# Optimization experiments

Hardware: AMD Instinct MI355X
Metric: run time of the kernel (lower is better)

## Reference

```python
"""Two post-norm layers of a bidirectional hybrid diffusion / flow-matching backbone over latent tokens.

Each layer: adaLN-modulated macaron half-step SwiGLU FFN -> parallel token mixing
(bidirectional Mamba-2 SSD | bidirectional mLSTM | bidirectional GLA) merged by per-channel
sigmoid gates and one output projection -> second macaron half-step SwiGLU FFN, every sub-layer
closed by DeepNorm post-LayerNorm  x <- LN(alpha*x + gate*f(x)).
Context tokens run through the same weights (modulated by c_ctx); the latent scans of every
direction start from that direction's final context state.

Inputs:  x (BATCH, SEQ, D_MODEL), c (BATCH, D_MODEL), ctx (BATCH, CTX_LEN, D_MODEL), c_ctx (D_MODEL,),
         per-layer weights stacked on a leading DEPTH axis.
Output:  latent stream (BATCH, SEQ, D_MODEL).
"""
import math
import functools
import jax
import jax.numpy as jnp
from jax import lax
import numpy as np

D_MODEL = 2048
BATCH = 4
SEQ = 4096
DEPTH = 2

GRID_W = 64
CTX_LEN = 256
CHUNK = 64
CONV_K = 3
N_MOD = 9
N_BRANCH = 3
D_FF = 11 * D_MODEL // 4
SSD_HEAD_DIM = 64
SSD_INNER = D_MODEL // 2
SSD_HEADS = SSD_INNER // SSD_HEAD_DIM
SSD_GROUPS = 4
SSD_HPG = SSD_HEADS // SSD_GROUPS
SSD_STATE = 64
SSD_XBC = SSD_INNER + 2 * SSD_GROUPS * SSD_STATE
ML_WIDTH = D_MODEL // 4
ML_HEADS = 4
ML_HEAD_DIM = ML_WIDTH // ML_HEADS
GLA_WIDTH = D_MODEL // 4
GLA_HEADS = 4
GLA_DV = GLA_WIDTH // GLA_HEADS
GLA_KEY_WIDTH = GLA_WIDTH // 2
GLA_DK = GLA_KEY_WIDTH // GLA_HEADS
GLA_RANK = 16
GLA_TAU = 16.0
DEEPNORM_ALPHA = (2 * DEPTH) ** 0.25
DEEPNORM_BETA = (8 * DEPTH) ** -0.25
EPS = 1e-5
IN_SIZES = (SSD_INNER, SSD_XBC, 2 * SSD_HEADS,
            ML_WIDTH, ML_WIDTH, ML_WIDTH, ML_WIDTH, 4 * ML_HEADS,
            GLA_KEY_WIDTH, GLA_KEY_WIDTH, GLA_WIDTH, GLA_WIDTH, 2 * GLA_RANK,
            N_BRANCH * D_MODEL)
IN_TOTAL = sum(IN_SIZES)


def _split(t, sizes):
    idx = [int(s) for s in np.cumsum(sizes)[:-1]]
    return jnp.split(t, idx, axis=-1)


def _chunks(t):
    return t.reshape(t.shape[0], t.shape[1] // CHUNK, CHUNK, *t.shape[2:])


def _causal_mask():
    return jnp.tril(jnp.ones((CHUNK, CHUNK), dtype=bool))


def layer_norm(x, g, b):
    xf = x.astype(jnp.float32)
    mu = jnp.mean(xf, axis=-1, keepdims=True)
    var = jnp.mean(jnp.square(xf - mu), axis=-1, keepdims=True)
    return ((xf - mu) * lax.rsqrt(var + EPS)).astype(x.dtype) * g + b


def group_norm(y, w, groups, center):
    shp = y.shape
    yf = y.astype(jnp.float32).reshape(*shp[:-1], groups, shp[-1] // groups)
    if center:
        yf = yf - jnp.mean(yf, axis=-1, keepdims=True)
    yf = yf * lax.rsqrt(jnp.mean(jnp.square(yf), axis=-1, keepdims=True) + EPS)
    return yf.reshape(shp).astype(y.dtype) * w


def swiglu(u, w_in, w_out):
    a, g = jnp.split(u @ w_in, 2, axis=-1)
    return (jax.nn.silu(g) * a) @ w_out


def short_conv(u, uc, w, b):
    bsz, T, ch = u.shape
    rows = T // GRID_W
    grid = u.reshape(bsz, rows, GRID_W, ch)
    y = lax.conv_general_dilated(grid, w[:, :, None, :], window_strides=(1, 1), padding='SAME',
                                 dimension_numbers=('NHWC', 'HWIO', 'NHWC'), feature_group_count=ch)
    yc = lax.conv_general_dilated(uc, w[1][:, None, :], window_strides=(1,), padding='SAME',
                                  dimension_numbers=('NWC', 'WIO', 'NWC'), feature_group_count=ch)
    return y.reshape(bsz, T, ch) + b, yc + b


def ssd_chunked(x, dt, bm, cm, state, need_out, a):
    out_dtype = x.dtype
    bsz, T = x.shape[:2]
    x, dt, bm, cm = (_chunks(t.astype(jnp.float32)) for t in (x, dt, bm, cm))
    acum = jnp.cumsum(dt * a, axis=2)
    a_end = acum[:, :, -1]
    w_end = jnp.exp(a_end[:, :, None] - acum) * dt
    s_loc = jnp.einsum('bclgn,bclgh,bclghp->bcghpn', bm, w_end, x)

    def step(h, inp):
        dec, s = inp
        return h * jnp.exp(dec)[..., None, None] + s, h

    h_fin, h_in = lax.scan(step, state, (jnp.moveaxis(a_end, 1, 0), jnp.moveaxis(s_loc, 1, 0)))
    if not need_out:
        return None, h_fin
    h_in = jnp.moveaxis(h_in, 0, 1)
    seg = acum[:, :, :, None] - acum[:, :, None, :]
    decay = jnp.exp(jnp.where(_causal_mask()[:, :, None, None], seg, -jnp.inf))
    cb = jnp.einsum('bclgn,bcsgn->bclsg', cm, bm)
    y = jnp.einsum('bclsg,bclsgh,bcsgh,bcsghp->bclghp', cb, decay, dt, x)
    y = y + jnp.einsum('bclgn,bcghpn,bclgh->bclghp', cm, h_in, jnp.exp(acum))
    return y.reshape(bsz, T, *y.shape[3:]).astype(out_dtype), h_fin


def mlstm_chunked(q, k, v, i_pre, f_pre, state, need_out):
    out_dtype = v.dtype
    bsz, T = v.shape[:2]
    q, k, v, ig, fg = (_chunks(t.astype(jnp.float32)) for t in (q, k, v, i_pre, f_pre))
    q = q * (ML_HEAD_DIM ** -0.5)
    b = jnp.cumsum(jax.nn.log_sigmoid(fg), axis=2)
    b_end = b[:, :, -1]
    a = b_end[:, :, None] - b + ig
    m_loc = jnp.max(a, axis=2)
    w = jnp.exp(a - m_loc[:, :, None])
    c_loc = jnp.einsum('bcjh,bcjhv,bcjhk->bchvk', w, v, k)
    n_loc = jnp.einsum('bcjh,bcjhk->bchk', w, k)

    def step(carry, inp):
        c_st, n_st, m_st = carry
        be, ml, cl, nl = inp
        m_new = jnp.maximum(be + m_st, ml)
        f_old = jnp.exp(be + m_st - m_new)
        f_new = jnp.exp(ml - m_new)
        new = (f_old[..., None, None] * c_st + f_new[..., None, None] * cl,
               f_old[..., None] * n_st + f_new[..., None] * nl,
               m_new)
        return new, carry

    fin, ent = lax.scan(step, state, tuple(jnp.moveaxis(t, 1, 0) for t in (b_end, m_loc, c_loc, n_loc)))
    if not need_out:
        return None, fin
    c_in, n_in, m_in = (jnp.moveaxis(t, 0, 1) for t in ent)
    dmat = b[:, :, :, None, :] - b[:, :, None, :, :] + ig[:, :, None, :, :]
    dmat = jnp.where(_causal_mask()[:, :, None], dmat, -jnp.inf)
    g = b + m_in[:, :, None, :]
    m_t = jnp.maximum(jnp.max(dmat, axis=3), g)
    s = jnp.exp(dmat - m_t[:, :, :, None, :]) * jnp.einsum('bcthk,bcjhk->bctjh', q, k)
    g_w = jnp.exp(g - m_t)
    num = jnp.einsum('bctjh,bcjhv->bcthv', s, v) + g_w[..., None] * jnp.einsum('bcthk,bchvk->bcthv', q, c_in)
    den = jnp.sum(s, axis=3) + g_w * jnp.einsum('bcthk,bchk->bcth', q, n_in)
    h = num / jnp.maximum(jnp.abs(den), jnp.exp(-m_t))[..., None]
    return h.reshape(bsz, T, *h.shape[3:]).astype(out_dtype), fin


def gla_chunked(q, k, v, log_a, state, need_out):
    out_dtype = v.dtype
    bsz, T = v.shape[:2]
    q, k, v, log_a = (_chunks(t.astype(jnp.float32)) for t in (q, k, v, log_a))
    q = q * (GLA_DK ** -0.5)
    b = jnp.cumsum(log_a, axis=2)
    b_end = b[:, :, -1]
    s_loc = jnp.einsum('bcjhk,bcjhv->bchkv', k * jnp.exp(b_end[:, :, None] - b), v)

    def step(s_st, inp):
        be, sl = inp
        return jnp.exp(be)[..., None] * s_st + sl, s_st

    s_fin, s_in = lax.scan(step, state, (jnp.moveaxis(b_end, 1, 0), jnp.moveaxis(s_loc, 1, 0)))
    if not need_out:
        return None, s_fin
    s_in = jnp.moveaxis(s_in, 0, 1)
    q_d = q * jnp.exp(b)
    k_d = k * jnp.exp(-b)
    att = jnp.where(_causal_mask(), jnp.einsum('bcthk,bcjhk->bchtj', q_d, k_d), 0.0)
    o = jnp.einsum('bchtj,bcjhv->bcthv', att, v) + jnp.einsum('bcthk,bchkv->bcthv', q_d, s_in)
    return o.reshape(bsz, T, *o.shape[3:]).astype(out_dtype), s_fin


def bidirectional(fn_f, fn_b, ctx_f, lat_f, ctx_b, lat_b, state0, need_ctx_out):
    rev = lambda ts: tuple(jnp.flip(t, axis=1) for t in ts)
    yc_f, s_f = fn_f(*ctx_f, state0, need_ctx_out)
    yl_f, _ = fn_f(*lat_f, s_f, True)
    yc_b, s_b = fn_b(*rev(ctx_b), state0, need_ctx_out)
    yl_b, _ = fn_b(*rev(lat_b), s_b, True)
    y_lat = yl_f + jnp.flip(yl_b, axis=1)
    y_ctx = (yc_f + jnp.flip(yc_b, axis=1)) if need_ctx_out else None
    return y_lat, y_ctx


def ssd_branch(lat, ctx, need_ctx_out, conv_w, conv_b, dt_bias, a_log, d_skip, norm_w, w_br):
    (z, xbc, dt), (zc, xbcc, dtc) = lat, ctx
    xbc, xbcc = short_conv(xbc, xbcc, conv_w, conv_b)

    def prep(t_xbc, t_dt):
        bsz, T = t_xbc.shape[:2]
        xs, bm, cm = _split(jax.nn.silu(t_xbc), (SSD_INNER, SSD_GROUPS * SSD_STATE, SSD_GROUPS * SSD_STATE))
        dts = jax.nn.softplus(t_dt.reshape(bsz, T, 2, SSD_GROUPS, SSD_HPG).astype(jnp.float32)
                              + dt_bias.reshape(2, SSD_GROUPS, SSD_HPG).astype(jnp.float32))
        return (xs.reshape(bsz, T, SSD_GROUPS, SSD_HPG, SSD_HEAD_DIM),
                bm.reshape(bsz, T, SSD_GROUPS, SSD_STATE),
                cm.reshape(bsz, T, SSD_GROUPS, SSD_STATE),
                dts[:, :, 0], dts[:, :, 1])

    xs, bm, cm, dt_f, dt_b = prep(xbc, dt)
    xsc, bmc, cmc, dtc_f, dtc_b = prep(xbcc, dtc)
    a = -jnp.exp(a_log.astype(jnp.float32)).reshape(2, SSD_GROUPS, SSD_HPG)
    state0 = jnp.zeros((xs.shape[0], SSD_GROUPS, SSD_HPG, SSD_HEAD_DIM, SSD_STATE), jnp.float32)
    y, yc = bidirectional(functools.partial(ssd_chunked, a=a[0]), functools.partial(ssd_chunked, a=a[1]),
                          (xsc, dtc_f, bmc, cmc), (xs, dt_f, bm, cm),
                          (xsc, dtc_b, bmc, cmc), (xs, dt_b, bm, cm), state0, need_ctx_out)

    def finish(yy, xx, zz):
        yy = (yy + d_skip.reshape(SSD_GROUPS, SSD_HPG, 1) * xx).reshape(zz.shape)
        return group_norm(yy * jax.nn.silu(zz), norm_w, SSD_GROUPS, False) @ w_br

    return finish(y, xs, z), (finish(yc, xsc, zc) if need_ctx_out else None)


def mlstm_branch(lat, ctx, need_ctx_out, conv_w, conv_b, gate_b, norm_w, w_br):
    (q, k, v, o, g), (qc, kc, vc, oc, gc) = lat, ctx
    qk, qkc = short_conv(jnp.concatenate([q, k], axis=-1), jnp.concatenate([qc, kc], axis=-1), conv_w, conv_b)

    def prep(t_qk, t_v, t_g):
        bsz, T = t_v.shape[:2]
        hq, hk = jnp.split(jax.nn.silu(t_qk), 2, axis=-1)
        hd = (bsz, T, ML_HEADS, ML_HEAD_DIM)
        gates = t_g.reshape(bsz, T, 2, 2, ML_HEADS) + gate_b
        return hq.reshape(hd), hk.reshape(hd), t_v.reshape(hd), gates

    hq, hk, hv, gt = prep(qk, v, g)
    hqc, hkc, hvc, gtc = prep(qkc, vc, gc)
    bsz = hq.shape[0]
    state0 = (jnp.zeros((bsz, ML_HEADS, ML_HEAD_DIM, ML_HEAD_DIM), jnp.float32),
              jnp.zeros((bsz, ML_HEADS, ML_HEAD_DIM), jnp.float32),
              jnp.zeros((bsz, ML_HEADS), jnp.float32))
    y, yc = bidirectional(mlstm_chunked, mlstm_chunked,
                          (hqc, hkc, hvc, gtc[:, :, 0, 0], gtc[:, :, 0, 1]),
                          (hq, hk, hv, gt[:, :, 0, 0], gt[:, :, 0, 1]),
                          (hqc, hkc, hvc, gtc[:, :, 1, 0], gtc[:, :, 1, 1]),
                          (hq, hk, hv, gt[:, :, 1, 0], gt[:, :, 1, 1]), state0, need_ctx_out)

    def finish(hh, oo):
        hh = jax.nn.sigmoid(oo) * hh.reshape(oo.shape)
        return group_norm(hh, norm_w, ML_HEADS, True) @ w_br

    return finish(y, o), (finish(yc, oc) if need_ctx_out else None)


def gla_branch(lat, ctx, need_ctx_out, w2, b2, norm_w, w_br):
    (q, k, v, r, lr), (qc, kc, vc, rc, lrc) = lat, ctx

    def prep(tq, tk, tv, tlr):
        bsz, T = tq.shape[:2]
        kd = (bsz, T, GLA_HEADS, GLA_DK)
        lr2 = tlr.reshape(bsz, T, 2, GLA_RANK)
        log_a = [(jax.nn.log_sigmoid((lr2[:, :, d] @ w2[d] + b2[d]).astype(jnp.float32)) / GLA_TAU).reshape(kd)
                 for d in range(2)]
        return tq.reshape(kd), tk.reshape(kd), tv.reshape(bsz, T, GLA_HEADS, GLA_DV), log_a[0], log_a[1]

    gq, gk, gv, la_f, la_b = prep(q, k, v, lr)
    gqc, gkc, gvc, lac_f, lac_b = prep(qc, kc, vc, lrc)
    state0 = jnp.zeros((gq.shape[0], GLA_HEADS, GLA_DK, GLA_DV), jnp.float32)
    y, yc = bidirectional(gla_chunked, gla_chunked,
                          (gqc, gkc, gvc, lac_f), (gq, gk, gv, la_f),
                          (gqc, gkc, gvc, lac_b), (gq, gk, gv, la_b), state0, need_ctx_out)

    def finish(oo, rr):
        return (group_norm(oo.reshape(rr.shape), norm_w, GLA_HEADS, True) * jax.nn.silu(rr)) @ w_br

    return finish(y, r), (finish(yc, rc) if need_ctx_out else None)


def _merge(b_ssd, b_ml, b_gla, gate_pre, merge_b, w_out):
    g = jax.nn.sigmoid(gate_pre.reshape(*gate_pre.shape[:-1], N_BRANCH, D_MODEL) + merge_b)
    return (g[..., 0, :] * b_ssd + g[..., 1, :] * b_ml + g[..., 2, :] * b_gla) @ w_out


def token_mixer(u, uc, need_ctx_out, w_in, merge_b, ssd_conv_w, ssd_conv_b, ssd_dt_bias, ssd_a_log, ssd_d,
                ssd_norm_w, ml_conv_w, ml_conv_b, ml_gate_b, ml_norm_w, gla_w2, gla_b2, gla_norm_w,
                w_br_ssd, w_br_ml, w_br_gla, w_out):
    pl = _split(u @ w_in, IN_SIZES)
    pc = _split(uc @ w_in, IN_SIZES)
    s_lat, s_ctx = ssd_branch(pl[0:3], pc[0:3], need_ctx_out, ssd_conv_w, ssd_conv_b, ssd_dt_bias,
                              ssd_a_log, ssd_d, ssd_norm_w, w_br_ssd)
    m_lat, m_ctx = mlstm_branch(pl[3:8], pc[3:8], need_ctx_out, ml_conv_w, ml_conv_b, ml_gate_b,
                                ml_norm_w, w_br_ml)
    g_lat, g_ctx = gla_branch(pl[8:13], pc[8:13], need_ctx_out, gla_w2, gla_b2, gla_norm_w, w_br_gla)
    y = _merge(s_lat, m_lat, g_lat, pl[13], merge_b, w_out)
    yc = _merge(s_ctx, m_ctx, g_ctx, pc[13], merge_b, w_out) if need_ctx_out else None
    return y, yc


def _sub_in(h, m, k):
    return h * (1.0 + m[3 * k + 1]) + m[3 * k]


def _sub_out(h, y, m, k, g, b):
    return layer_norm(DEEPNORM_ALPHA * h + m[3 * k + 2] * y, g, b)


def setup_inputs(seed: int = 0) -> dict:
    key = jax.random.key(seed)
    ks = list(jax.random.split(key, 32))

    def nrm(i, shape, scale):
        return jax.random.normal(ks[i], shape, jnp.float32) * scale

    D, L = D_MODEL, DEPTH
    u_dt = jax.random.uniform(ks[30], (L, 2, SSD_HEADS), jnp.float32)
    dt0 = jnp.exp(u_dt * (math.log(0.1) - math.log(0.001)) + math.log(0.001))
    f_bias = jnp.stack([jnp.zeros((ML_HEADS,), jnp.float32), jnp.linspace(3.0, 6.0, ML_HEADS, dtype=jnp.float32)])
    return {
        'x': nrm(0, (BATCH, SEQ, D), 1.0),
        'c': nrm(1, (BATCH, D), 1.0),
        'ctx': nrm(2, (BATCH, CTX_LEN, D), 1.0),
        'c_ctx': nrm(3, (D,), 1.0),
        'w_mod': nrm(4, (L, D, N_MOD * D), 0.5 * D ** -0.5),
        'b_mod': nrm(5, (L, N_MOD * D), 0.02),
        'ln_g': 1.0 + nrm(6, (L, 3, D), 0.02),
        'ln_b': nrm(7, (L, 3, D), 0.02),
        'ffn_w_in': nrm(8, (L, 2, D, 2 * D_FF), D ** -0.5),
        'ffn_w_out': nrm(9, (L, 2, D_FF, D), DEEPNORM_BETA * D_FF ** -0.5),
        'w_in': nrm(10, (L, D, IN_TOTAL), D ** -0.5),
        'merge_b': nrm(11, (L, N_BRANCH, D), 0.02),
        'ssd_conv_w': nrm(12, (L, CONV_K, CONV_K, SSD_XBC), 1.0 / CONV_K),
        'ssd_conv_b': nrm(13, (L, SSD_XBC), 0.02),
        'ssd_dt_bias': dt0 + jnp.log(-jnp.expm1(-dt0)),
        'ssd_a_log': jnp.log(jax.random.uniform(ks[14], (L, 2, SSD_HEADS), jnp.float32, 1.0, 16.0)),
        'ssd_d': 1.0 + nrm(15, (L, SSD_HEADS), 0.1),
        'ssd_norm_w': 1.0 + nrm(16, (L, SSD_INNER), 0.02),
        'ml_conv_w': nrm(17, (L, CONV_K, CONV_K, 2 * ML_WIDTH), 1.0 / CONV_K),
        'ml_conv_b': nrm(18, (L, 2 * ML_WIDTH), 0.02),
        'ml_gate_b': nrm(19, (L, 2, 2, ML_HEADS), 0.1) + f_bias,
        'ml_norm_w': 1.0 + nrm(20, (L, ML_WIDTH), 0.02),
        'gla_w2': nrm(21, (L, 2, GLA_RANK, GLA_KEY_WIDTH), GLA_RANK ** -0.5),
        'gla_b2': nrm(22, (L, 2, GLA_KEY_WIDTH), 0.1),
        'gla_norm_w': 1.0 + nrm(23, (L, GLA_WIDTH), 0.02),
        'w_br_ssd': nrm(24, (L, SSD_INNER, D), DEEPNORM_BETA * SSD_INNER ** -0.5),
        'w_br_ml': nrm(25, (L, ML_WIDTH, D), DEEPNORM_BETA * ML_WIDTH ** -0.5),
        'w_br_gla': nrm(26, (L, GLA_WIDTH, D), DEEPNORM_BETA * GLA_WIDTH ** -0.5),
        'w_out': nrm(27, (L, D, D), DEEPNORM_BETA * D ** -0.5),
    }


def reference(x, c, ctx, c_ctx, w_mod, b_mod, ln_g, ln_b, ffn_w_in, ffn_w_out, w_in, merge_b,
              ssd_conv_w, ssd_conv_b, ssd_dt_bias, ssd_a_log, ssd_d, ssd_norm_w,
              ml_conv_w, ml_conv_b, ml_gate_b, ml_norm_w, gla_w2, gla_b2, gla_norm_w,
              w_br_ssd, w_br_ml, w_br_gla, w_out):
    h, hc = x, ctx
    for l in range(DEPTH):
        need_ctx_out = l < DEPTH - 1
        m_lat = jnp.moveaxis((jax.nn.silu(c) @ w_mod[l] + b_mod[l]).reshape(-1, N_MOD, D_MODEL), 1, 0)[:, :, None, :]
        m_ctx = (jax.nn.silu(c_ctx) @ w_mod[l] + b_mod[l]).reshape(N_MOD, D_MODEL)
        h = _sub_out(h, 0.5 * swiglu(_sub_in(h, m_lat, 0), ffn_w_in[l, 0], ffn_w_out[l, 0]), m_lat, 0, ln_g[l, 0], ln_b[l, 0])
        hc = _sub_out(hc, 0.5 * swiglu(_sub_in(hc, m_ctx, 0), ffn_w_in[l, 0], ffn_w_out[l, 0]), m_ctx, 0, ln_g[l, 0], ln_b[l, 0])
        y, yc = token_mixer(_sub_in(h, m_lat, 1), _sub_in(hc, m_ctx, 1), need_ctx_out, w_in[l], merge_b[l],
                            ssd_conv_w[l], ssd_conv_b[l], ssd_dt_bias[l], ssd_a_log[l], ssd_d[l], ssd_norm_w[l],
                            ml_conv_w[l], ml_conv_b[l], ml_gate_b[l], ml_norm_w[l],
                            gla_w2[l], gla_b2[l], gla_norm_w[l], w_br_ssd[l], w_br_ml[l], w_br_gla[l], w_out[l])
        h = _sub_out(h, y, m_lat, 1, ln_g[l, 1], ln_b[l, 1])
        h = _sub_out(h, 0.5 * swiglu(_sub_in(h, m_lat, 2), ffn_w_in[l, 1], ffn_w_out[l, 1]), m_lat, 2, ln_g[l, 2], ln_b[l, 2])
        if need_ctx_out:
            hc = _sub_out(hc, yc, m_ctx, 1, ln_g[l, 1], ln_b[l, 1])
            hc = _sub_out(hc, 0.5 * swiglu(_sub_in(hc, m_ctx, 2), ffn_w_in[l, 1], ffn_w_out[l, 1]), m_ctx, 2, ln_g[l, 2], ln_b[l, 2])
    return h
```

## Files before the change

### kernel.hip

```cpp
#include <hip/hip_runtime.h>
#include <cstdio>
#include <cstdint>

#ifndef MK_PER_PHASE
#define MK_PER_PHASE 0
#endif
#ifndef PROBE
#define PROBE 0
#endif

namespace pg8 {
#define PG8_LAS __attribute__((address_space(3)))
typedef unsigned short bf16_t;
typedef short bf16x8 __attribute__((ext_vector_type(8)));
typedef float f32x4 __attribute__((ext_vector_type(4)));
typedef unsigned u32x4 __attribute__((ext_vector_type(4)));
constexpr int BM = 256, BK = 64, HALF = 128, HTB = HALF * BK * 2, STAGE_BYTES = 8 * HTB, NXCD = 8, WGM = 8;

__host__ __device__ __forceinline__ int lds_byte(int r, int c) { const int st = (r >> 4) * 2 + (c >> 5), rr = r & 15, cc = c & 31, ob = rr * 64 + cc * 2; return st * 1024 + (ob ^ (((ob >> 9) & 1) << 5)); }
__host__ __device__ __forceinline__ void stage_rc(int b, int& R, int& C) { const int st = b / 1024, sb = b % 1024, swz = sb ^ (((sb >> 9) & 1) << 5); R = (st >> 1) * 16 + swz / 64; C = (st & 1) * 32 + (swz % 64) / 2; }
__host__ __device__ __forceinline__ int perm32(int rho) { const int n = rho >> 4, i = rho & 15; return 8 * (i >> 2) + 4 * n + (i & 3); }

struct Unit { int pm, pn; };
struct Gemm { const bf16_t* A; const bf16_t* Bt; int M, N, K, lda, ldb; };

struct StaticOrder {
    int nM, nN, nwg, G, c;
    __host__ __device__ void init(int M, int N, int G_, int c_) { nM = M / BM; nN = N / BM; nwg = nM * nN; G = G_; c = c_; }
    __host__ __device__ bool next(int i, Unit& u) const {
        const long L = (long)i * G + c; if (L >= nwg) return false;
        int wgid = (int)L; { const int q = nwg / NXCD, r = nwg % NXCD, xcd = wgid % NXCD, off = wgid / NXCD; wgid = (xcd < r ? xcd * (q + 1) : r * (q + 1) + (xcd - r) * q) + off; }
        const int nig = WGM * nN, gid = wgid / nig, fm = gid * WGM, gsz = (nM - fm) < WGM ? (nM - fm) : WGM;
        u.pm = fm + ((wgid % nig) % gsz); u.pn = (wgid % nig) / gsz; return true;
    }
    __device__ __forceinline__ void a_ready(const Unit&) const {}
    __device__ __forceinline__ void done(const Unit&) const {}
};

__device__ __forceinline__ unsigned cvt_pk_bf16(float lo, float hi) { unsigned r; asm volatile("v_cvt_pk_bf16_f32 %0, %1, %2" : "=v"(r) : "v"(lo), "v"(hi)); return r; }
__device__ __forceinline__ float bf_lo(unsigned w) { return __uint_as_float(w << 16); }
__device__ __forceinline__ float bf_hi(unsigned w) { return __uint_as_float(w & 0xffff0000u); }
__device__ __forceinline__ float fsigmoid(float x) { return __builtin_amdgcn_rcpf(1.0f + __expf(-x)); }

struct EpiBf16 {
    static constexpr bool PERM = true, AFTER_DRAIN = false;
    bf16_t* O; int ldc;
    __device__ __forceinline__ void operator()(const f32x4 (&acc)[2][2][4][2], const Unit& u, int wr, int wc, int fr, int fq) const {
        const int row0 = u.pm * BM + wr * 64 + fr, col0 = u.pn * BM + wc * 32 + 8 * fq;
#pragma unroll
        for (int ai = 0; ai < 2; ++ai)
#pragma unroll
            for (int m = 0; m < 4; ++m) { bf16_t* rowp = O + (size_t)(row0 + ai * HALF + m * 16) * ldc + col0;
#pragma unroll
                for (int bj = 0; bj < 2; ++bj) { const f32x4 v0 = acc[ai][bj][m][0], v1 = acc[ai][bj][m][1];
                    u32x4 w; w.x = cvt_pk_bf16(v0[0], v0[1]); w.y = cvt_pk_bf16(v0[2], v0[3]); w.z = cvt_pk_bf16(v1[0], v1[1]); w.w = cvt_pk_bf16(v1[2], v1[3]);
                    *(u32x4*)(rowp + bj * HALF) = w; } }
    }
};
struct EpiSwiGLU {
    static constexpr bool PERM = true, AFTER_DRAIN = false;
    bf16_t* O; int ldc;
    __device__ __forceinline__ void operator()(const f32x4 (&acc)[2][2][4][2], const Unit& u, int wr, int wc, int fr, int fq) const {
        const int row0 = u.pm * BM + wr * 64 + fr, col0 = u.pn * HALF + wc * 32 + 8 * fq;
#pragma unroll
        for (int ai = 0; ai < 2; ++ai)
#pragma unroll
            for (int m = 0; m < 4; ++m) { bf16_t* rowp = O + (size_t)(row0 + ai * HALF + m * 16) * ldc + col0;
                float o[8];
#pragma unroll
                for (int n = 0; n < 2; ++n)
#pragma unroll
                    for (int j = 0; j < 4; ++j) { const float a = acc[ai][0][m][n][j], g = acc[ai][1][m][n][j]; o[n * 4 + j] = a * g * fsigmoid(g); }
                u32x4 w; w.x = cvt_pk_bf16(o[0], o[1]); w.y = cvt_pk_bf16(o[2], o[3]); w.z = cvt_pk_bf16(o[4], o[5]); w.w = cvt_pk_bf16(o[6], o[7]);
                *(u32x4*)rowp = w; }
    }
};
struct EpiInProj {
    static constexpr bool PERM = true, AFTER_DRAIN = false;
    bf16_t* P; int ldp; float* PN; int nwide_tiles;
    __device__ __forceinline__ void operator()(const f32x4 (&acc)[2][2][4][2], const Unit& u, int wr, int wc, int fr, int fq) const {
        const int row0 = u.pm * BM + wr * 64 + fr;
        if (u.pn < nwide_tiles) {
            const int col0 = u.pn * BM + wc * 32 + 8 * fq;
#pragma unroll
            for (int ai = 0; ai < 2; ++ai)
#pragma unroll
                for (int m = 0; m < 4; ++m) { bf16_t* rowp = P + (size_t)(row0 + ai * HALF + m * 16) * ldp + col0;
#pragma unroll
                    for (int bj = 0; bj < 2; ++bj) { const f32x4 v0 = acc[ai][bj][m][0], v1 = acc[ai][bj][m][1];
                        u32x4 w; w.x = cvt_pk_bf16(v0[0], v0[1]); w.y = cvt_pk_bf16(v0[2], v0[3]); w.z = cvt_pk_bf16(v1[0], v1[1]); w.w = cvt_pk_bf16(v1[2], v1[3]);
                        *(u32x4*)(rowp + bj * HALF) = w; } }
        } else {
            const int col0 = wc * 32 + 8 * fq;
#pragma unroll
            for (int ai = 0; ai < 2; ++ai)
#pragma unroll
                for (int m = 0; m < 4; ++m) { float* rowp = PN + (size_t)(row0 + ai * HALF + m * 16) * 256 + col0;
#pragma unroll
                    for (int bj = 0; bj < 2; ++bj) { *(f32x4*)(rowp + bj * HALF) = acc[ai][bj][m][0]; *(f32x4*)(rowp + bj * HALF + 4) = acc[ai][bj][m][1]; } }
        }
    }
};
template <int STAGE> struct EpiBranch {
    static constexpr bool PERM = true, AFTER_DRAIN = false;
    const bf16_t* G; int ldg; const float* mb; float* MACC; bf16_t* MRG; int ldc;
    __device__ __forceinline__ void operator()(const f32x4 (&acc)[2][2][4][2], const Unit& u, int wr, int wc, int fr, int fq) const {
        const int row0 = u.pm * BM + wr * 64 + fr, col0 = u.pn * BM + wc * 32 + 8 * fq;
#pragma unroll
        for (int ai = 0; ai < 2; ++ai)
#pragma unroll
            for (int m = 0; m < 4; ++m) { const size_t row = (size_t)(row0 + ai * HALF + m * 16);
#pragma unroll
                for (int bj = 0; bj < 2; ++bj) { const int col = col0 + bj * HALF;
                    const u32x4 gw = *(const u32x4*)(G + row * ldg + col); const f32x4 b0 = *(const f32x4*)(mb + col), b1 = *(const f32x4*)(mb + col + 4);
                    f32x4 g0, g1;
                    g0[0] = fsigmoid(bf_lo(gw.x) + b0[0]); g0[1] = fsigmoid(bf_hi(gw.x) + b0[1]); g0[2] = fsigmoid(bf_lo(gw.y) + b0[2]); g0[3] = fsigmoid(bf_hi(gw.y) + b0[3]);
                    g1[0] = fsigmoid(bf_lo(gw.z) + b1[0]); g1[1] = fsigmoid(bf_hi(gw.z) + b1[1]); g1[2] = fsigmoid(bf_lo(gw.w) + b1[2]); g1[3] = fsigmoid(bf_hi(gw.w) + b1[3]);
                    f32x4 v0 = g0 * acc[ai][bj][m][0], v1 = g1 * acc[ai][bj][m][1];
                    float* mp = MACC + row * ldc + col;
                    if (STAGE >= 1) { v0 += *(const f32x4*)mp; v1 += *(const f32x4*)(mp + 4); }
                    if (STAGE <= 1) { *(f32x4*)mp = v0; *(f32x4*)(mp + 4) = v1; }
                    else { u32x4 w; w.x = cvt_pk_bf16(v0[0], v0[1]); w.y = cvt_pk_bf16(v0[2], v0[3]); w.z = cvt_pk_bf16(v1[0], v1[1]); w.w = cvt_pk_bf16(v1[2], v1[3]);
                        *(u32x4*)(MRG + row * ldc + col) = w; } } }
    }
};

template <class Epi, class Sched, bool ALIGN_EPI = false, bool SP2 = false>
__device__ __forceinline__ void gemm_phase(PG8_LAS unsigned char* lds, const Gemm g, const Sched& S, const Epi& E) {
    int tid_ = threadIdx.x; asm volatile("" : "+v"(tid_));
    const int tid = tid_, wid = __builtin_amdgcn_readfirstlane(tid >> 6), lane = tid & 63, wr = wid >> 2, wc = wid & 3, fr = lane & 15, fq = lane >> 4;
    const int K = g.K, nt = K / BK;
    unsigned voffA[2], voffB[2];
#pragma unroll
    for (int i = 0; i < 2; ++i) { int R, C; stage_rc(tid * 16 + i * 8192, R, C); const int Rb = Epi::PERM ? ((R & ~31) + perm32(R & 31)) : R;
        voffA[i] = (unsigned)(R * g.lda + C) * 2u; voffB[i] = (unsigned)(Rb * g.ldb + C) * 2u; }
    const size_t kstep = (size_t)(BK * 2);
    const size_t hstepA = (size_t)HALF * g.lda * 2, hstepB = (size_t)HALF * g.ldb * 2;
    const size_t tstepA = 2 * hstepA, tstepB = 2 * hstepB;
    const unsigned ldsw = (unsigned)wid * 1024u;
    const int aoff = lds_byte(wr * 64 + fr, fq * 8), boff = lds_byte(wc * 32 + fr, fq * 8);
#define PG8_SA(b, h) (((b) * 2 + (h)) * HTB)
#define PG8_SB(b, h) ((4 + (b) * 2 + (h)) * HTB)
#define PG8_STAGE(bufoff, gbase, voff) do { _Pragma("unroll") for (int _i = 0; _i < 2; ++_i) \
        __builtin_amdgcn_global_load_lds((const unsigned*)((const char*)(gbase) + (voff)[_i]), (PG8_LAS unsigned*)(lds + (bufoff) + ldsw + _i * 8192), 16, 0, 0); } while (0)
#define PG8_LDA(dst, b, h) do { _Pragma("unroll") for (int m = 0; m < 4; ++m) _Pragma("unroll") for (int k = 0; k < 2; ++k) dst[m][k] = *(const PG8_LAS bf16x8*)(lds + PG8_SA(b, h) + aoff + m * 2048 + k * 1024); } while (0)
#define PG8_LDB(dst, b, h) do { _Pragma("unroll") for (int n = 0; n < 2; ++n) _Pragma("unroll") for (int k = 0; k < 2; ++k) dst[n][k] = *(const PG8_LAS bf16x8*)(lds + PG8_SB(b, h) + boff + n * 2048 + k * 1024); } while (0)
#define PG8_MMA(ai, bj, At, Bt) do { __builtin_amdgcn_s_setprio(1); _Pragma("unroll") for (int m = 0; m < 4; ++m) _Pragma("unroll") for (int n = 0; n < 2; ++n) _Pragma("unroll") for (int k = 0; k < 2; ++k) \
        acc[ai][bj][m][n] = __builtin_amdgcn_mfma_f32_16x16x32_bf16(Bt[n][k], At[m][k], acc[ai][bj][m][n], 0, 0, 0); __builtin_amdgcn_s_setprio(0); } while (0)
#define PG8_WAIT_V(n) asm volatile("s_waitcnt vmcnt(" #n ")" ::: "memory")
#define PG8_WAIT_L(n) asm volatile("s_waitcnt lgkmcnt(" #n ")" ::: "memory")
#define PG8_BAR __builtin_amdgcn_s_barrier()
#define PG8_SCHED __builtin_amdgcn_sched_barrier(0)
    Unit cur, nxt; int ui = 0;
    if (!S.next(0, cur)) return;
    f32x4 acc[2][2][4][2];
#pragma unroll
    for (int a = 0; a < 2; ++a)
#pragma unroll
        for (int b = 0; b < 2; ++b)
#pragma unroll
            for (int m = 0; m < 4; ++m)
#pragma unroll
                for (int n = 0; n < 2; ++n) acc[a][b][m][n] = (f32x4){0.f, 0.f, 0.f, 0.f};
    bf16x8 At[4][2], B0[2][2], B1[2][2];
    const char* cA = (const char*)g.A + (size_t)cur.pm * tstepA; const char* cB = (const char*)g.Bt + (size_t)cur.pn * tstepB;
    S.a_ready(cur);
    if constexpr (SP2) {
        PG8_STAGE(PG8_SB(0, 0), cB, voffB); PG8_STAGE(PG8_SB(0, 1), cB + hstepB, voffB); PG8_STAGE(PG8_SA(0, 0), cA, voffA); PG8_STAGE(PG8_SA(0, 1), cA + hstepA, voffA);
        if (wr == 1) PG8_BAR;
        PG8_WAIT_V(2); PG8_BAR;
        PG8_STAGE(PG8_SB(1, 0), cB + kstep, voffB); PG8_STAGE(PG8_SA(1, 0), cA + kstep, voffA); PG8_STAGE(PG8_SB(1, 1), cB + hstepB + kstep, voffB);
        PG8_WAIT_V(6); PG8_BAR;
    } else {
        PG8_STAGE(PG8_SB(0, 0), cB, voffB); PG8_STAGE(PG8_SA(0, 0), cA, voffA); PG8_STAGE(PG8_SB(0, 1), cB + hstepB, voffB); PG8_STAGE(PG8_SA(0, 1), cA + hstepA, voffA);
        if (wr == 1) PG8_BAR;
        PG8_WAIT_V(4); PG8_BAR;
        PG8_STAGE(PG8_SB(1, 0), cB + kstep, voffB); PG8_STAGE(PG8_SA(1, 0), cA + kstep, voffA); PG8_STAGE(PG8_SB(1, 1), cB + hstepB + kstep, voffB);
        PG8_WAIT_V(6); PG8_BAR;
    }
    for (;;) {
        const bool has_next = S.next(ui + 1, nxt);
        const char* nA = has_next ? (const char*)g.A + (size_t)nxt.pm * tstepA : cA; const char* nB = has_next ? (const char*)g.Bt + (size_t)nxt.pn * tstepB : cB;
        for (int t = 0; t < nt; t += 2) {
            const bool last = (t == nt - 2);
            const char* a1 = cA + (size_t)(t + 1) * kstep;
            const char* a2 = last ? nA : cA + (size_t)(t + 2) * kstep; const char* b2 = last ? nB : cB + (size_t)(t + 2) * kstep;
            const char* a3 = a2 + kstep; const char* b3 = b2 + kstep;
            if (last && has_next) S.a_ready(nxt);
            if constexpr (SP2) {
            PG8_LDB(B0, 0, 0); PG8_LDB(B1, 0, 1); PG8_SCHED; PG8_LDA(At, 0, 0); PG8_STAGE(PG8_SA(1, 1), a1 + hstepA, voffA);
            PG8_WAIT_V(8); PG8_WAIT_L(0); PG8_BAR; PG8_MMA(0, 0, At, B0); PG8_MMA(0, 1, At, B1); PG8_BAR; PG8_SCHED;
            PG8_LDA(At, 0, 1); PG8_STAGE(PG8_SB(0, 0), b2, voffB); PG8_STAGE(PG8_SB(0, 1), b2 + hstepB, voffB); PG8_STAGE(PG8_SA(0, 0), a2, voffA);
            PG8_WAIT_V(8); PG8_WAIT_L(0); PG8_BAR; PG8_MMA(1, 0, At, B0); PG8_MMA(1, 1, At, B1); PG8_BAR; PG8_SCHED;
            PG8_LDB(B0, 1, 0); PG8_LDB(B1, 1, 1); PG8_SCHED; PG8_LDA(At, 1, 0); PG8_STAGE(PG8_SA(0, 1), a2 + hstepA, voffA);
            PG8_WAIT_V(8); PG8_WAIT_L(0); PG8_BAR; PG8_MMA(0, 0, At, B0); PG8_MMA(0, 1, At, B1); PG8_BAR; PG8_SCHED;
            PG8_LDA(At, 1, 1); PG8_STAGE(PG8_SB(1, 0), b3, voffB); PG8_STAGE(PG8_SB(1, 1), b3 + hstepB, voffB); PG8_STAGE(PG8_SA(1, 0), a3, voffA);
            PG8_WAIT_V(8); PG8_WAIT_L(0); PG8_BAR; PG8_MMA(1, 0, At, B0); PG8_MMA(1, 1, At, B1); PG8_BAR; PG8_SCHED;
            } else {
            PG8_LDB(B0, 0, 0); PG8_SCHED; PG8_LDA(At, 0, 0); PG8_STAGE(PG8_SA(1, 1), a1 + hstepA, voffA);
            PG8_WAIT_L(8); PG8_BAR; PG8_WAIT_L(0); PG8_MMA(0, 0, At, B0); PG8_BAR; PG8_SCHED;
            PG8_LDB(B1, 0, 1); PG8_STAGE(PG8_SB(0, 0), b2, voffB);
            PG8_BAR; PG8_WAIT_L(0); PG8_MMA(0, 1, At, B1); PG8_BAR;
            PG8_LDA(At, 0, 1); PG8_STAGE(PG8_SA(0, 0), a2, voffA);
            PG8_BAR; PG8_WAIT_L(0); PG8_MMA(1, 0, At, B0); PG8_BAR; PG8_SCHED;
            PG8_STAGE(PG8_SB(0, 1), b2 + hstepB, voffB);
            PG8_WAIT_V(6); PG8_BAR; PG8_MMA(1, 1, At, B1); PG8_BAR;
            PG8_LDB(B0, 1, 0); PG8_SCHED; PG8_LDA(At, 1, 0); PG8_STAGE(PG8_SA(0, 1), a2 + hstepA, voffA);
            PG8_WAIT_L(8); PG8_BAR; PG8_WAIT_L(0); PG8_MMA(0, 0, At, B0); PG8_BAR; PG8_SCHED;
            PG8_LDB(B1, 1, 1); PG8_STAGE(PG8_SB(1, 0), b3, voffB);
            PG8_BAR; PG8_WAIT_L(0); PG8_MMA(0, 1, At, B1); PG8_BAR;
            PG8_LDA(At, 1, 1); PG8_STAGE(PG8_SA(1, 0), a3, voffA);
            PG8_BAR; PG8_WAIT_L(0); PG8_MMA(1, 0, At, B0); PG8_BAR; PG8_SCHED;
            PG8_STAGE(PG8_SB(1, 1), b3 + hstepB, voffB);
            PG8_WAIT_V(6); PG8_BAR; PG8_MMA(1, 1, At, B1); PG8_BAR;
            }
        }
        if constexpr (ALIGN_EPI) { if (wr == 0) PG8_BAR; }
        if constexpr (!Epi::AFTER_DRAIN) { E(acc, cur, wr, wc, fr, fq); S.done(cur); }
        if (!has_next) break;
#pragma unroll
        for (int a = 0; a < 2; ++a)
#pragma unroll
            for (int b = 0; b < 2; ++b)
#pragma unroll
                for (int m = 0; m < 4; ++m)
#pragma unroll
                    for (int n = 0; n < 2; ++n) acc[a][b][m][n] = (f32x4){0.f, 0.f, 0.f, 0.f};
        cur = nxt; cA = nA; cB = nB; ++ui;
        if constexpr (ALIGN_EPI) { if (wr == 1) PG8_BAR; }
    }
    PG8_WAIT_V(0);
    if constexpr (!ALIGN_EPI) { if (wr == 0) PG8_BAR; }
    PG8_BAR;
#undef PG8_SA
#undef PG8_SB
#undef PG8_STAGE
#undef PG8_LDA
#undef PG8_LDB
#undef PG8_MMA
#undef PG8_WAIT_V
#undef PG8_WAIT_L
#undef PG8_BAR
#undef PG8_SCHED
}
}

#define PG8_SP2 true
#define PG8_ALIGN true

constexpr int NWAVES = 8;
constexpr int D = 2048, NB = 4, SEQ = 4096, CTXL = 256, DEPTH = 2;
constexpr int ML = NB * SEQ, MC = NB * CTXL, M = ML + MC;
constexpr int DFF = 5632, NFF = 2 * DFF, NMOD = 9 * D;
constexpr int NSRC = 12368, NWIDE = 12288, NIN = 12544;
constexpr int CVW = 2560;
constexpr float EPS = 1e-5f, ALPHA = 1.4142135623730951f;
constexpr int PC_Z = 0, PC_XBC = 1024, PC_MQ = 2560, PC_MV = 3584, PC_MO = 4096, PC_GQ = 4608, PC_GK = 4864, PC_GV = 5120, PC_GR = 5632, PC_GATE = 6144;

constexpr size_t MiB = 1u << 20;
constexpr size_t WS_CTL = 0, CTL_ZERO_BYTES = 1 * MiB;
constexpr size_t WS_MOD = 1 * MiB;
constexpr size_t WS_WB = 2 * MiB;
constexpr size_t WB_FIN = 0, WB_FOUT = WB_FIN + 2 * (size_t)NFF * D * 2, WB_WIN = WB_FOUT + 2 * (size_t)D * DFF * 2, WB_BRS = WB_WIN + (size_t)NIN * D * 2,
                 WB_BRM = WB_BRS + (size_t)D * 1024 * 2, WB_BRG = WB_BRM + (size_t)D * 512 * 2, WB_OUT = WB_BRG + (size_t)D * 512 * 2, WB_END = WB_OUT + (size_t)D * D * 2;
static_assert(WB_END <= 200 * MiB, "weights region");
constexpr size_t WS_H = 202 * MiB;
constexpr size_t WS_U = 338 * MiB;
constexpr size_t WS_Y = 406 * MiB;
constexpr size_t WS_BIG = 474 * MiB;
constexpr size_t WS_PN = 882 * MiB;
constexpr size_t WS_CV = 899 * MiB;
constexpr size_t WS_DT = 984 * MiB;
constexpr size_t WS_DA = WS_DT + (size_t)M * 32 * 4;
constexpr size_t WS_MLG = 989 * MiB;
constexpr size_t WS_DEN = WS_MLG + (size_t)M * 16 * 4;
constexpr size_t WS_GD = 991 * MiB;
constexpr size_t WS_YS = 1025 * MiB;
constexpr size_t WS_END = 1297 * MiB;
static_assert(WS_H + (size_t)M * D * 4 <= WS_U && WS_U + (size_t)M * D * 2 <= WS_Y && WS_Y + (size_t)M * D * 2 <= WS_BIG && WS_BIG + (size_t)M * NWIDE * 2 <= WS_PN &&
              WS_PN + (size_t)M * 256 * 4 <= WS_CV && WS_CV + (size_t)M * CVW * 2 <= WS_DT && WS_DA + (size_t)M * 32 * 4 <= WS_MLG && WS_DEN + 2 * (size_t)M * 4 * 4 <= WS_GD &&
              WS_GD + (size_t)M * 512 * 4 <= WS_YS && WS_YS + 2 * (size_t)M * D * 4 <= WS_END, "d_ws map");
constexpr int CW_BAR = 4096;

constexpr int RING_OFF = 0, RING_BYTES = 131072;
constexpr int LDSCTL_OFF = RING_BYTES, MISC_OFF = LDSCTL_OFF + 320;
constexpr int LDS_BYTES = 147456;

#define GAS __attribute__((address_space(1)))
#define LAS __attribute__((address_space(3)))
typedef unsigned short bf16;
typedef unsigned v4u __attribute__((ext_vector_type(4)));
typedef unsigned v2u __attribute__((ext_vector_type(2)));
typedef float f32x4 __attribute__((ext_vector_type(4)));
#define LDS_WAIT() asm volatile("s_waitcnt lgkmcnt(0)" ::: "memory")
#define VM_WAIT() asm volatile("s_waitcnt vmcnt(0)" ::: "memory")
__device__ __forceinline__ unsigned f2bf(float f) { unsigned u = __builtin_bit_cast(unsigned, f); return (u + 0x7fffu + ((u >> 16) & 1u)) >> 16; }
__device__ __forceinline__ unsigned pk2(float lo, float hi) { return f2bf(lo) | (f2bf(hi) << 16); }
__device__ __forceinline__ float bflo(unsigned w) { return __uint_as_float(w << 16); }
__device__ __forceinline__ float bfhi(unsigned w) { return __uint_as_float(w & 0xffff0000u); }
__device__ __forceinline__ float silu_f(float x) { return x / (1.0f + __expf(-x)); }
__device__ __forceinline__ float sigm_f(float x) { return 1.0f / (1.0f + __expf(-x)); }
__device__ __forceinline__ float softplus_f(float x) { return fmaxf(x, 0.f) + log1pf(__expf(-fabsf(x))); }

#define XB_TMO      128
#define XB_XCNT(j)  (256  + 64 * (j))
#define XB_XSUB(j)  (1280 + 64 * (j))
#define XB_XGEN(j)  (2304 + 64 * (j))
#define XB_TOP      3328
#define XB_TOPGEN   3392
#define XCD_BAR_WORDS 3456
#define XB_SPIN_CAP (1u << 18)
__device__ __forceinline__ unsigned xb_ld(unsigned* p)              { return __hip_atomic_load(p, __ATOMIC_RELAXED, __HIP_MEMORY_SCOPE_AGENT); }
__device__ __forceinline__ unsigned xb_add(unsigned* p, unsigned v) { return __hip_atomic_fetch_add(p, v, __ATOMIC_RELAXED, __HIP_MEMORY_SCOPE_AGENT); }
__device__ __forceinline__ unsigned xb_xcc_id() { return (unsigned)__builtin_amdgcn_s_getreg((3 << 11) | 20) & 0xFu; }
#define XB_SPIN(cond, bar) do { unsigned _sp = 0; while (cond) { __builtin_amdgcn_s_sleep(1); \
    if ((++_sp & 255u) == 0u) { if (xb_ld(&(bar)[XB_TMO])) break; if (_sp > XB_SPIN_CAP) { atomicAdd(&(bar)[XB_TMO], 1u); break; } } } } while (0)
struct XcdBarrier { unsigned* bar; unsigned x; volatile LAS unsigned* st; };
__device__ __forceinline__ XcdBarrier xcd_barrier_post(unsigned* bar, volatile LAS unsigned* st) {
    XcdBarrier b; b.bar = bar; b.x = xb_xcc_id(); b.st = st;
    if (threadIdx.x == 0) (void)xb_add(&bar[XB_XCNT(b.x)], 1u);
    return b;
}
__device__ __forceinline__ void xcd_barrier_complete(unsigned* bar, unsigned x, unsigned& nloc, unsigned& nx) {
    const unsigned G = gridDim.x * gridDim.y * gridDim.z;
    unsigned sum, cnt, mine, sp = 0u;
    for (;;) {
        sum = 0u; cnt = 0u; mine = 0u;
#pragma unroll
        for (unsigned j = 0; j < 16; ++j) { const unsigned c = xb_ld(&bar[XB_XCNT(j)]); sum += c; cnt += (c > 0u) ? 1u : 0u; mine = (j == x) ? c : mine; }
        if (sum == G) break;
        __builtin_amdgcn_s_sleep(1);
        if ((++sp & 255u) == 0u) { if (xb_ld(&bar[XB_TMO])) break; if (sp > XB_SPIN_CAP) { atomicAdd(&bar[XB_TMO], 1u); break; } }
    }
    nloc = mine > 0u ? mine : 1u; nx = cnt > 0u ? cnt : 1u;
}
__device__ __forceinline__ void xcd_barrier(const XcdBarrier& b) {
    asm volatile("s_waitcnt vmcnt(0)" ::: "memory");
    __syncthreads();
    if (threadIdx.x == 0) {
        unsigned* bar = b.bar; asm volatile("" : "+s"(bar));
        __builtin_amdgcn_s_waitcnt(0);
        unsigned nloc = b.st[0], nx = b.st[1];
        if (nloc == 0u) { xcd_barrier_complete(bar, b.x, nloc, nx); b.st[0] = nloc; b.st[1] = nx; }
        const unsigned old = xb_add(&bar[XB_XSUB(b.x)], 1u);
        const unsigned gen = old / nloc;
        if (old + 1u == (gen + 1u) * nloc) {
            __builtin_amdgcn_fence(__ATOMIC_RELEASE, "agent");
            asm volatile("s_waitcnt vmcnt(0)" ::: "memory");
            const unsigned og = xb_add(&bar[XB_TOP], 1u);
            const unsigned tg = og / nx;
            if (og + 1u == (tg + 1u) * nx) xb_add(&bar[XB_TOPGEN], 1u);
            else XB_SPIN(xb_ld(&bar[XB_TOPGEN]) == tg, bar);
            __builtin_amdgcn_fence(__ATOMIC_ACQUIRE, "agent");
            xb_add(&bar[XB_XGEN(b.x)], 1u);
            asm volatile("s_waitcnt vmcnt(0)" ::: "memory");
        } else {
            XB_SPIN(xb_ld(&bar[XB_XGEN(b.x)]) == gen, bar);
            __builtin_amdgcn_fence(__ATOMIC_ACQUIRE, "agent");
            asm volatile("s_waitcnt vmcnt(0)" ::: "memory");
        }
    }
    __syncthreads();
}

struct Args { const float* in[29]; float* out; unsigned char* ws; int ph_lo, ph_hi; };
enum { I_X = 0, I_C, I_CTX, I_CCTX, I_WMOD, I_BMOD, I_LNG, I_LNB, I_FWIN, I_FWOUT, I_WIN, I_MERGEB, I_SCW, I_SCB, I_SDTB, I_SALOG, I_SD, I_SNW,
       I_MCW, I_MCB, I_MGB, I_MNW, I_GW2, I_GB2, I_GNW, I_WBS, I_WBM, I_WBG, I_WOUT };
#define CAS __attribute__((address_space(4)))
struct Frame {
    LAS unsigned char* lds;
    int tid, lane, wave, G, gw, NGW;
    const float* const CAS* in; float* out; unsigned char* ws;
};
__device__ __forceinline__ Frame mkframe(LAS unsigned char* lds) {
    Frame F; F.lds = lds;
    int t = threadIdx.x; asm volatile("" : "+v"(t));
    F.tid = t; F.lane = t & 63; F.wave = __builtin_amdgcn_readfirstlane(t >> 6);
    F.G = gridDim.x; F.gw = blockIdx.x * NWAVES + F.wave; F.NGW = F.G * NWAVES;
    const CAS Args* a = (const CAS Args*)__builtin_amdgcn_kernarg_segment_ptr(); asm volatile("" : "+s"(a));
    F.in = a->in; F.out = a->out; F.ws = a->ws;
    return F;
}
__device__ __forceinline__ float wave_sum(float v) {
#pragma unroll
    for (int o = 1; o < 64; o <<= 1) v += __shfl_xor(v, o);
    return v;
}
__device__ __forceinline__ float half_sum(float v) {
#pragma unroll
    for (int o = 1; o < 32; o <<= 1) v += __shfl_xor(v, o);
    return v;
}

__device__ __forceinline__ void tr_item(const float* W, int ldw, int k0, int c0, int ncols, bf16* WT, int ldt, int r0, LAS float* scr, int lane) {
    const int n_ = lane & 31;
#pragma unroll 8
    for (int i = 0; i < 32; ++i) { const int kk = 2 * i + (lane >> 5); scr[kk * 33 + n_] = (n_ < ncols) ? W[(size_t)(k0 + kk) * ldw + c0 + n_] : 0.f; }
    LDS_WAIT(); asm volatile("" ::: "memory");
    const int c = lane & 7;
#pragma unroll
    for (int j = 0; j < 4; ++j) { const int n = (lane >> 3) + 8 * j; const LAS float* s = scr + (8 * c) * 33 + n;
        v4u o; o.x = pk2(s[0 * 33], s[1 * 33]); o.y = pk2(s[2 * 33], s[3 * 33]); o.z = pk2(s[4 * 33], s[5 * 33]); o.w = pk2(s[6 * 33], s[7 * 33]);
        *(GAS v4u*)(WT + (size_t)(r0 + n) * ldt + k0 + 8 * c) = o; }
    LDS_WAIT(); asm volatile("" ::: "memory");
}
__device__ __forceinline__ void convert_weights(Frame& F, int l) {
    LAS float* scr = (LAS float*)(F.lds + RING_OFF + F.wave * 16384);
    unsigned char* wb = F.ws + WS_WB;
    constexpr int I_FI = (D / 64) * (NFF / 32), I_FO = (DFF / 64) * (D / 32), I_IN = (D / 64) * (NIN / 32), I_BS = (1024 / 64) * (D / 32), I_BM = (512 / 64) * (D / 32), I_O = (D / 64) * (D / 32);
    constexpr int NITEMS = 2 * I_FI + 2 * I_FO + I_IN + I_BS + 2 * I_BM + I_O;
    for (int it = F.gw; it < NITEMS; it += F.NGW) {
        int r = it;
        if (r < 2 * I_FI) { const int f = r / I_FI; r -= f * I_FI; const int kb = r / (NFF / 32), nb = r % (NFF / 32), c0 = 32 * nb;
            const int r0 = c0 < DFF ? 256 * (c0 / 128) + (c0 % 128) : 256 * ((c0 - DFF) / 128) + 128 + ((c0 - DFF) % 128);
            tr_item(F.in[I_FWIN] + (size_t)(l * 2 + f) * D * NFF, NFF, 64 * kb, c0, 32, (bf16*)(wb + WB_FIN) + (size_t)f * NFF * D, D, r0, scr, F.lane); continue; }
        r -= 2 * I_FI;
        if (r < 2 * I_FO) { const int f = r / I_FO; r -= f * I_FO; const int kb = r / (D / 32), nb = r % (D / 32);
            tr_item(F.in[I_FWOUT] + (size_t)(l * 2 + f) * DFF * D, D, 64 * kb, 32 * nb, 32, (bf16*)(wb + WB_FOUT) + (size_t)f * D * DFF, DFF, 32 * nb, scr, F.lane); continue; }
        r -= 2 * I_FO;
        if (r < I_IN) { const int kb = r / (NIN / 32), db = r % (NIN / 32), r0 = 32 * db; int c0 = 0, nc = 32;
            if (r0 < 2560) c0 = r0; else if (r0 < 4608) c0 = r0 - 2560 + 2592; else if (r0 < 6144) c0 = r0 - 4608 + 4656; else if (r0 < NWIDE) c0 = r0 - 6144 + 6224;
            else if (r0 == NWIDE) c0 = 2560; else if (r0 == NWIDE + 32) c0 = 6192; else if (r0 == NWIDE + 64) { c0 = 4640; nc = 16; } else nc = 0;
            tr_item(F.in[I_WIN] + (size_t)l * D * NSRC, NSRC, 64 * kb, c0, nc, (bf16*)(wb + WB_WIN), D, r0, scr, F.lane); continue; }
        r -= I_IN;
        if (r < I_BS) { const int kb = r / (D / 32), nb = r % (D / 32); tr_item(F.in[I_WBS] + (size_t)l * 1024 * D, D, 64 * kb, 32 * nb, 32, (bf16*)(wb + WB_BRS), 1024, 32 * nb, scr, F.lane); continue; }
        r -= I_BS;
        if (r < I_BM) { const int kb = r / (D / 32), nb = r % (D / 32); tr_item(F.in[I_WBM] + (size_t)l * 512 * D, D, 64 * kb, 32 * nb, 32, (bf16*)(wb + WB_BRM), 512, 32 * nb, scr, F.lane); continue; }
        r -= I_BM;
        if (r < I_BM) { const int kb = r / (D / 32), nb = r % (D / 32); tr_item(F.in[I_WBG] + (size_t)l * 512 * D, D, 64 * kb, 32 * nb, 32, (bf16*)(wb + WB_BRG), 512, 32 * nb, scr, F.lane); continue; }
        r -= I_BM;
        { const int kb = r / (D / 32), nb = r % (D / 32); tr_item(F.in[I_WOUT] + (size_t)l * D * D, D, 64 * kb, 32 * nb, 32, (bf16*)(wb + WB_OUT), D, 32 * nb, scr, F.lane); }
    }
}
__device__ __forceinline__ void mod_phase(Frame& F) {
    LAS float* ss = (LAS float*)(F.lds + RING_OFF);
    LAS float* red = (LAS float*)(F.lds + RING_OFF + 40960);
    float* MOD = (float*)(F.ws + WS_MOD);
    __syncthreads();
    for (int i = F.tid; i < 5 * D; i += NWAVES * 64) { const int b = i / D, k = i % D; const float v = b < NB ? F.in[I_C][b * D + k] : F.in[I_CCTX][k]; ss[i] = silu_f(v); }
    __syncthreads();
    const int half = F.lane >> 5, cl = F.lane & 31;
    for (int unit = blockIdx.x; unit < 2 * (NMOD / 128); unit += F.G) {
        const int l = unit / (NMOD / 128), col0 = (unit % (NMOD / 128)) * 128;
        const float* wp = F.in[I_WMOD] + (size_t)l * D * NMOD + col0 + 4 * cl;
        f32x4 a0 = {0.f, 0.f, 0.f, 0.f}, a1 = a0, a2 = a0, a3 = a0, a4 = a0;
#pragma unroll 8
        for (int i = 0; i < 128; ++i) { const int k = 256 * F.wave + 2 * i + half; const f32x4 wv = *(const GAS f32x4*)(wp + (size_t)k * NMOD);
            a0 += ss[k] * wv; a1 += ss[D + k] * wv; a2 += ss[2 * D + k] * wv; a3 += ss[3 * D + k] * wv; a4 += ss[4 * D + k] * wv; }
#pragma unroll
        for (int j = 0; j < 4; ++j) { a0[j] += __shfl_xor(a0[j], 32); a1[j] += __shfl_xor(a1[j], 32); a2[j] += __shfl_xor(a2[j], 32); a3[j] += __shfl_xor(a3[j], 32); a4[j] += __shfl_xor(a4[j], 32); }
        if (F.lane < 32) { LAS f32x4* rp = (LAS f32x4*)(red + F.wave * 640) + cl; rp[0] = a0; rp[32] = a1; rp[64] = a2; rp[96] = a3; rp[128] = a4; }
        __syncthreads();
        for (int o = F.tid; o < 640; o += NWAVES * 64) { const int b = o / 128, cc = o % 128; float s = F.in[I_BMOD][l * NMOD + col0 + cc];
#pragma unroll
            for (int w = 0; w < 8; ++w) s += red[w * 640 + o];
            MOD[(size_t)(l * 5 + b) * NMOD + col0 + cc] = s; }
        __syncthreads();
    }
}
__device__ __forceinline__ void modulate_rows(Frame& F, int l, int k, int rows) {
    const float* MOD = (const float*)(F.ws + WS_MOD); bf16* U = (bf16*)(F.ws + WS_U);
    for (int r = F.gw; r < rows; r += F.NGW) {
        const int b = r < ML ? r / SEQ : NB;
        const float* hp = r < ML ? F.in[I_X] + (size_t)r * D : F.in[I_CTX] + (size_t)(r - ML) * D;
        const float* mA = MOD + (size_t)(l * 5 + b) * NMOD + (3 * k + 1) * D; const float* mB = MOD + (size_t)(l * 5 + b) * NMOD + (3 * k) * D;
#pragma unroll
        for (int j = 0; j < 8; ++j) { const int c = 4 * F.lane + 256 * j; const f32x4 h = *(const GAS f32x4*)(hp + c), a = *(const GAS f32x4*)(mA + c), bb = *(const GAS f32x4*)(mB + c);
            const f32x4 u = h * (1.0f + a) + bb; v2u w; w.x = pk2(u[0], u[1]); w.y = pk2(u[2], u[3]); *(GAS v2u*)(U + (size_t)r * D + c) = w; }
    }
}
__device__ __forceinline__ void ln_rows(Frame& F, int l, int k, float gate_scale, bool hin_input, int ln_idx, int lnx, int kn, bool write_u, bool final_out, int rows, bool dummy = false) {
    const float* MOD = (const float*)(F.ws + WS_MOD); bf16* U = (bf16*)(F.ws + (dummy ? WS_YS + 136 * MiB : WS_U)); const bf16* Y = (const bf16*)(F.ws + WS_Y); const float* H = (const float*)(F.ws + WS_H); float* HO = (float*)(F.ws + (dummy ? WS_YS : WS_H));
    const float* lg = F.in[I_LNG] + (size_t)(l * 3 + ln_idx) * D; const float* lb = F.in[I_LNB] + (size_t)(l * 3 + ln_idx) * D;
    for (int rr = F.gw; rr < rows; rr += 2 * F.NGW) {
        f32x4 t[2][8]; float s[2] = {0.f, 0.f}; int rw[2], bw[2];
#pragma unroll
        for (int q = 0; q < 2; ++q) { const int r = rr + q * F.NGW; rw[q] = r; const int rc = r < rows ? r : rr; const int b = rc < ML ? rc / SEQ : NB; bw[q] = b;
            const float* hp = hin_input ? (rc < ML ? F.in[I_X] + (size_t)rc * D : F.in[I_CTX] + (size_t)(rc - ML) * D) : H + (size_t)rc * D;
            const float* mg = MOD + (size_t)(l * 5 + b) * NMOD + (3 * k + 2) * D;
#pragma unroll
            for (int j = 0; j < 8; ++j) { const int c = 4 * F.lane + 256 * j; const f32x4 h = *(const GAS f32x4*)(hp + c), g = *(const GAS f32x4*)(mg + c); const v2u yw = *(const GAS v2u*)(Y + (size_t)rc * D + c);
                f32x4 y; y[0] = bflo(yw.x); y[1] = bfhi(yw.x); y[2] = bflo(yw.y); y[3] = bfhi(yw.y);
                t[q][j] = ALPHA * h + (gate_scale * g) * y; s[q] += (t[q][j][0] + t[q][j][1]) + (t[q][j][2] + t[q][j][3]); } }
#pragma unroll
        for (int q = 0; q < 2; ++q) { const int r = rw[q]; if (r >= rows) continue; const int b = bw[q];
            const float mean = wave_sum(s[q]) * (1.f / D); float s2 = 0.f;
#pragma unroll
            for (int j = 0; j < 8; ++j) { t[q][j] = t[q][j] - mean; s2 += (t[q][j][0] * t[q][j][0] + t[q][j][1] * t[q][j][1]) + (t[q][j][2] * t[q][j][2] + t[q][j][3] * t[q][j][3]); }
            const float rstd = 1.f / sqrtf(wave_sum(s2) * (1.f / D) + EPS);
            const float* mA = MOD + (size_t)(lnx * 5 + b) * NMOD + (3 * kn + 1) * D; const float* mB = MOD + (size_t)(lnx * 5 + b) * NMOD + (3 * kn) * D;
#pragma unroll
            for (int j = 0; j < 8; ++j) { const int c = 4 * F.lane + 256 * j; const f32x4 g = *(const GAS f32x4*)(lg + c), be = *(const GAS f32x4*)(lb + c);
                const f32x4 o = t[q][j] * rstd * g + be;
                if (final_out && !dummy) { if (r < ML) *(GAS f32x4*)(F.out + (size_t)r * D + c) = o; }
                else *(GAS f32x4*)(HO + (size_t)r * D + c) = o;
                if (write_u) { const f32x4 a = *(const GAS f32x4*)(mA + c), bb = *(const GAS f32x4*)(mB + c); const f32x4 u = o * (1.0f + a) + bb;
                    v2u w; w.x = pk2(u[0], u[1]); w.y = pk2(u[2], u[3]); *(GAS v2u*)(U + (size_t)r * D + c) = w; } } }
    }
}
__device__ __forceinline__ void prep_phase(Frame& F, int l, int mode = 3) {
    const bf16* P = (const bf16*)(F.ws + WS_BIG); bf16* CV = (bf16*)(F.ws + WS_CV); const float* PN = (const float*)(F.ws + WS_PN);
    const int gt = blockIdx.x * (NWAVES * 64) + F.tid, NT = F.G * NWAVES * 64;
    if (mode & 1) {
        constexpr int NCG = CVW / 8;
        const int nx = (F.G % 8 == 0) ? 8 : 1, wpx = F.G / nx, xcd = (int)blockIdx.x % nx, wix = (int)blockIdx.x / nx;
        const int RS = (wpx * NWAVES * 64) / NCG;
        const int lt = wix * (NWAVES * 64) + F.tid, cg = lt % NCG, ch0 = cg * 8;
        const int rows_x = (M + nx - 1) / nx, rlo = xcd * rows_x, rhi = (rlo + rows_x < M) ? rlo + rows_x : M;
        const int rbeg = rlo + lt / NCG;
        if (lt / NCG < RS) {
            const float* w9; const float* bs; int wst;
            if (ch0 < 1536) { w9 = F.in[I_SCW] + (size_t)l * 9 * 1536 + ch0; bs = F.in[I_SCB] + l * 1536 + ch0; wst = 1536; }
            else { w9 = F.in[I_MCW] + (size_t)l * 9 * 1024 + (ch0 - 1536); bs = F.in[I_MCB] + l * 1024 + (ch0 - 1536); wst = 1024; }
            f32x4 wa[9], wb[9];
#pragma unroll
            for (int t9 = 0; t9 < 9; ++t9) { wa[t9] = *(const GAS f32x4*)(w9 + t9 * wst); wb[t9] = *(const GAS f32x4*)(w9 + t9 * wst + 4); }
            const f32x4 b0 = *(const GAS f32x4*)bs, b1 = *(const GAS f32x4*)(bs + 4);
            for (int r = rbeg; r < rhi; r += RS) {
                f32x4 a0 = b0, a1 = b1;
                const bf16* pin = P + (size_t)r * NWIDE + PC_XBC + ch0;
                if (r < ML) { const int t = r % SEQ, gr = t >> 6, gc = t & 63;
#pragma unroll
                    for (int dr = -1; dr <= 1; ++dr)
#pragma unroll
                        for (int dc = -1; dc <= 1; ++dc) { if (gr + dr < 0 || gr + dr > 63 || gc + dc < 0 || gc + dc > 63) continue;
                            const v4u xv = *(const GAS v4u*)(pin + (ptrdiff_t)(dr * 64 + dc) * NWIDE); const f32x4 w0 = wa[(dr + 1) * 3 + (dc + 1)], w1 = wb[(dr + 1) * 3 + (dc + 1)];
                            a0[0] += bflo(xv.x) * w0[0]; a0[1] += bfhi(xv.x) * w0[1]; a0[2] += bflo(xv.y) * w0[2]; a0[3] += bfhi(xv.y) * w0[3];
                            a1[0] += bflo(xv.z) * w1[0]; a1[1] += bfhi(xv.z) * w1[1]; a1[2] += bflo(xv.w) * w1[2]; a1[3] += bfhi(xv.w) * w1[3]; }
                } else { const int t = (r - ML) % CTXL;
#pragma unroll
                    for (int dc = -1; dc <= 1; ++dc) { if (t + dc < 0 || t + dc >= CTXL) continue;
                        const v4u xv = *(const GAS v4u*)(pin + (ptrdiff_t)dc * NWIDE); const f32x4 w0 = wa[3 + (dc + 1)], w1 = wb[3 + (dc + 1)];
                        a0[0] += bflo(xv.x) * w0[0]; a0[1] += bfhi(xv.x) * w0[1]; a0[2] += bflo(xv.y) * w0[2]; a0[3] += bfhi(xv.y) * w0[3];
                        a1[0] += bflo(xv.z) * w1[0]; a1[1] += bfhi(xv.z) * w1[1]; a1[2] += bflo(xv.w) * w1[2]; a1[3] += bfhi(xv.w) * w1[3]; }
                }
                v4u o; o.x = pk2(silu_f(a0[0]), silu_f(a0[1])); o.y = pk2(silu_f(a0[2]), silu_f(a0[3])); o.z = pk2(silu_f(a1[0]), silu_f(a1[1])); o.w = pk2(silu_f(a1[2]), silu_f(a1[3]));
                *(GAS v4u*)(CV + (size_t)r * CVW + ch0) = o;
            }
        }
    }
    float* DT = (float*)(F.ws + WS_DT); float* DA = (float*)(F.ws + WS_DA); float* MLG = (float*)(F.ws + WS_MLG); float* GD = (float*)(F.ws + WS_GD);
    if (mode & 2) {
        const int c = F.tid, d = c >> 8, j = c & 255;
        const float* w2 = F.in[I_GW2] + (size_t)(l * 2 + d) * 16 * 256 + j; const float b2 = F.in[I_GB2][(l * 2 + d) * 256 + j];
        float w2r[16];
#pragma unroll
        for (int q = 0; q < 16; ++q) w2r[q] = w2[q * 256];
        const float cb = c < 32 ? F.in[I_SDTB][l * 32 + c] : (c < 48 ? F.in[I_MGB][l * 16 + (c - 32)] : 0.f);
        const int pc = c < 32 ? c : (c < 48 ? 64 + (c - 32) : 0);
        int r = blockIdx.x;
        f32x4 n0, n1, n2, n3; float ns = 0.f;
        if (r < M) { const float* pn = PN + (size_t)r * 256; n0 = *(const GAS f32x4*)(pn + 32 + d * 16); n1 = *(const GAS f32x4*)(pn + 36 + d * 16); n2 = *(const GAS f32x4*)(pn + 40 + d * 16); n3 = *(const GAS f32x4*)(pn + 44 + d * 16); ns = pn[pc]; }
        for (; r < M; r += F.G) {
            const f32x4 l0 = n0, l1 = n1, l2 = n2, l3 = n3; const float sv = ns;
            const int rn = r + F.G;
            if (rn < M) { const float* pn = PN + (size_t)rn * 256; n0 = *(const GAS f32x4*)(pn + 32 + d * 16); n1 = *(const GAS f32x4*)(pn + 36 + d * 16); n2 = *(const GAS f32x4*)(pn + 40 + d * 16); n3 = *(const GAS f32x4*)(pn + 44 + d * 16); ns = pn[pc]; }
            float z = b2;
#pragma unroll
            for (int q = 0; q < 4; ++q) { z += l0[q] * w2r[q]; z += l1[q] * w2r[4 + q]; z += l2[q] * w2r[8 + q]; z += l3[q] * w2r[12 + q]; }
            const float ls = fminf(z, 0.f) - __logf(1.0f + __expf(-fabsf(z)));
            GD[(size_t)r * 512 + c] = ls * (1.0f / 16.0f);
            if (c < 32) DT[(size_t)r * 32 + c] = softplus_f(sv + cb);
            else if (c < 48) { const int i = c - 32; const float g = sv + cb;
                MLG[(size_t)r * 16 + i] = ((i >> 2) & 1) ? (fminf(g, 0.f) - log1pf(__expf(-fabsf(g)))) : g; }
        }
    }
}
#define LBAR() do { asm volatile("s_waitcnt lgkmcnt(0)" ::: "memory"); __builtin_amdgcn_s_barrier(); asm volatile("" ::: "memory"); } while (0)
typedef float f32x16 __attribute__((ext_vector_type(16)));
typedef short bf16x8v __attribute__((ext_vector_type(8)));
__device__ __forceinline__ void unpack8(const v4u w, float (&o)[8]) { o[0] = bflo(w.x); o[1] = bfhi(w.x); o[2] = bflo(w.y); o[3] = bfhi(w.y); o[4] = bflo(w.z); o[5] = bfhi(w.z); o[6] = bflo(w.w); o[7] = bfhi(w.w); }
template <int KS> __device__ __forceinline__ void mma_tile(f32x16& acc, const LAS unsigned char* A, int sa, int rA, const LAS unsigned char* B, int sb, int rB, int r, int h) {
#pragma unroll
    for (int s = 0; s < KS; ++s) { const int kb = (16 * s + 8 * h) * 2;
        const bf16x8v a = *(const LAS bf16x8v*)(A + (rA + r) * sa + kb), b = *(const LAS bf16x8v*)(B + (rB + r) * sb + kb);
        acc = __builtin_amdgcn_mfma_f32_32x32x16_bf16(a, b, acc, 0, 0, 0); }
}
__device__ __forceinline__ void store_tile_T(const f32x16& acc, LAS unsigned char* img, int stride, int row0, int k0, int r, int h) {
#pragma unroll
    for (int g = 0; g < 4; ++g) { v2u w; w.x = pk2(acc[4 * g], acc[4 * g + 1]); w.y = pk2(acc[4 * g + 2], acc[4 * g + 3]);
        *(LAS v2u*)(img + (row0 + r) * stride + (k0 + 8 * g + 4 * h) * 2) = w; }
}
__device__ __forceinline__ float wave_incl_scan(float v, int lane) {
#pragma unroll
    for (int o = 1; o < 64; o <<= 1) { const float t = __shfl_up(v, o); if (lane >= o) v += t; }
    return v;
}
__device__ __forceinline__ int scan_chunk_row0(int b, int d, int c) {
    if (c < CTXL / 64) return ML + b * CTXL + 64 * (d ? CTXL / 64 - 1 - c : c);
    const int lc = c - CTXL / 64; return b * SEQ + 64 * (d ? SEQ / 64 - 1 - lc : lc);
}
template <int KIND> __device__ __forceinline__ void scan_chunked(Frame& F, int l, int task) {
    constexpr int DK = KIND == 1 ? 128 : 64, NVT = KIND == 0 ? 2 : (KIND == 1 ? 5 : 4), DVR = KIND == 0 ? 64 : 128, NKT = DK / 32;
    constexpr int NST = NKT * NVT, NOT = 2 * NVT, ST_PW = (NST + 7) / 8, OT_PW = (NOT + 7) / 8;
    constexpr int SQ = (DK + 8) * 2, SJ = 144;
    constexpr int O_QA = 0, O_KA = O_QA + 64 * SQ, O_VT = O_KA + 64 * SQ, O_KET = O_VT + NVT * 32 * SJ, O_AIM = O_KET + DK * SJ, O_STI = O_AIM + 64 * SJ, O_TAB = O_STI + NVT * 32 * SQ;
    constexpr int O_BC = O_TAB + 2048;
    static_assert(O_TAB + 2048 + (KIND == 2 ? 16384 + 2048 : 0) <= RING_BYTES, "scan LDS");
    LAS unsigned char* L = F.lds;
    LAS float* T1 = (LAS float*)(L + O_TAB); LAS float* T2 = T1 + 64; LAS float* T3 = T2 + 64; LAS float* ET = T3 + 64; LAS float* EJ = ET + 64; LAS float* DEC = EJ + 64;
    LAS float* BC = (LAS float*)(L + O_BC); LAS float* TOT = BC + 4096;
    int tid_ = F.tid; asm volatile("" : "+v"(tid_));
    const int tid = tid_, lane = tid & 63, w = __builtin_amdgcn_readfirstlane(tid >> 6), r = lane & 31, h = lane >> 5;
    int b, d, hd;
    if (KIND == 0) { b = task >> 5; d = (task >> 4) & 1; hd = task & 15; } else { b = task >> 3; d = (task >> 2) & 1; hd = task & 3; }
    const bf16* CV = (const bf16*)(F.ws + WS_CV); const bf16* P = (const bf16*)(F.ws + WS_BIG);
    float* YS = (float*)(F.ws + WS_YS) + (size_t)d * M * D; float* DEN = (float*)(F.ws + WS_DEN) + (size_t)d * M * 4;
    const bf16 *qsrc, *ksrc, *vsrc; int qpitch, vpitch, ycol;
    if (KIND == 0) { qsrc = CV + 1280 + (hd >> 2) * 64; ksrc = CV + 1024 + (hd >> 2) * 64; vsrc = CV + hd * 64; qpitch = CVW; vpitch = CVW; ycol = hd * 64; }
    else if (KIND == 1) { qsrc = CV + 1536 + hd * 128; ksrc = CV + 2048 + hd * 128; vsrc = P + PC_MV + hd * 128; qpitch = CVW; vpitch = NWIDE; ycol = 1024 + hd * 128; }
    else { qsrc = P + PC_GQ + hd * 64; ksrc = P + PC_GK + hd * 64; vsrc = P + PC_GV + hd * 128; qpitch = NWIDE; vpitch = NWIDE; ycol = 1536 + hd * 128; }
    const float* sc1; float aneg = 0.f;
    if (KIND == 0) { sc1 = (const float*)(F.ws + WS_DT) + d * 16 + hd; aneg = -__expf(F.in[I_SALOG][l * 32 + d * 16 + hd]); }
    else sc1 = (const float*)(F.ws + WS_MLG) + d * 8 + hd;
    const float* gdsrc = (const float*)(F.ws + WS_GD) + d * 256 + hd * 64;
    const int pr = tid & 31, grp = tid >> 5;
    const bool isq = (DK == 128) || grp < 8;
    const int qkg = (DK == 128) ? grp : (grp & 7);
    const bool hasv = (DVR == 128) || grp < 8;
    int sti[ST_PW], oti[OT_PW];
#pragma unroll
    for (int s = 0; s < ST_PW; ++s) { const int i = (KIND == 0) ? (w >= 4 ? w - 4 : NST) : (w + 8 * s); sti[s] = (i < NST) ? i : -1; }
#pragma unroll
    for (int s = 0; s < OT_PW; ++s) { const int i = (KIND == 0) ? (w < 4 ? w : NOT) : (w + 8 * s); oti[s] = (i < NOT) ? i : -1; }
    const int p1i = (KIND == 1) ? (w >= 4 ? w - 4 : -1) : (w < 4 ? w : -1);
    f32x16 st[ST_PW];
#pragma unroll
    for (int s = 0; s < ST_PW; ++s)
#pragma unroll
        for (int i = 0; i < 16; ++i) st[s][i] = 0.f;
    for (int i = tid; i < NVT * 32 * SQ / 4; i += NWAVES * 64) ((LAS unsigned*)(L + O_STI))[i] = 0u;
    if (KIND == 1) for (int i = tid; i < 32 * SJ / 4; i += NWAVES * 64) ((LAS unsigned*)(L + O_VT + 128 * SJ))[i] = (i < SJ / 4) ? 0x3f803f80u : 0u;
    v4u rq[2], rk[2], rv[2]; float rs1 = 0.f, rs2 = 0.f; f32x4 rg[4];
    constexpr int NCH = (CTXL + SEQ) / 64;
#define SCAN_PREFETCH(ROW0) do { const size_t r0_ = (size_t)((ROW0) + 2 * pr), r1_ = r0_ + 1; \
        if (DK == 128) { rq[0] = *(const GAS v4u*)(qsrc + r0_ * qpitch + 8 * qkg); rq[1] = *(const GAS v4u*)(qsrc + r1_ * qpitch + 8 * qkg); rk[0] = *(const GAS v4u*)(ksrc + r0_ * qpitch + 8 * qkg); rk[1] = *(const GAS v4u*)(ksrc + r1_ * qpitch + 8 * qkg); } \
        else { const bf16* sp_ = isq ? qsrc : ksrc; rq[0] = *(const GAS v4u*)(sp_ + r0_ * qpitch + 8 * qkg); rq[1] = *(const GAS v4u*)(sp_ + r1_ * qpitch + 8 * qkg); } \
        if (hasv) { rv[0] = *(const GAS v4u*)(vsrc + r0_ * vpitch + 8 * grp); rv[1] = *(const GAS v4u*)(vsrc + r1_ * vpitch + 8 * grp); } \
        if (KIND != 2) { if (w == 0) { rs1 = sc1[(size_t)((ROW0) + lane) * (KIND == 0 ? 32 : 16)]; if (KIND == 1) rs2 = sc1[(size_t)((ROW0) + lane) * 16 + 4]; } } \
        else if (grp < 8) { rg[0] = *(const GAS f32x4*)(gdsrc + r0_ * 512 + 8 * grp); rg[1] = *(const GAS f32x4*)(gdsrc + r0_ * 512 + 8 * grp + 4); rg[2] = *(const GAS f32x4*)(gdsrc + r1_ * 512 + 8 * grp); rg[3] = *(const GAS f32x4*)(gdsrc + r1_ * 512 + 8 * grp + 4); } \
    } while (0)
    SCAN_PREFETCH(scan_chunk_row0(b, d, 0));
    LBAR();
    for (int c = 0; c < NCH; ++c) {
        const int row0 = scan_chunk_row0(b, d, c);
        if (KIND != 2) {
            if (w == 0) {
                constexpr float L2E = 1.4426950408889634f;
                const float lg = (KIND == 0) ? rs1 * aneg : rs2;
                const float inc = wave_incl_scan(lg, lane), tot = __shfl(inc, 63);
                const float cs = d ? (tot - inc + lg) : inc;
                const float ii = (KIND == 1) ? rs1 : 0.f;
                T1[lane] = cs * L2E; T2[lane] = (cs - ii) * L2E; T3[lane] = (KIND == 0) ? rs1 : 1.f;
                ET[lane] = __expf(cs); EJ[lane] = __expf(tot - cs + ii) * ((KIND == 0) ? rs1 : 1.f);
                if (lane == 0) DEC[0] = __expf(tot);
            }
        } else {
            if (grp < 8) { *(LAS f32x4*)(BC + (2 * pr) * 64 + 8 * grp) = rg[0]; *(LAS f32x4*)(BC + (2 * pr) * 64 + 8 * grp + 4) = rg[1]; *(LAS f32x4*)(BC + (2 * pr + 1) * 64 + 8 * grp) = rg[2]; *(LAS f32x4*)(BC + (2 * pr + 1) * 64 + 8 * grp + 4) = rg[3]; }
        }
        LBAR();
        if (KIND == 2) {
            const int k = tid & 63, sg = tid >> 6; float v[8]; float run = 0.f;
#pragma unroll
            for (int i = 0; i < 8; ++i) { const int j = d ? 7 - i : i; run += BC[(8 * sg + j) * 64 + k]; v[j] = run; }
            TOT[sg * 64 + k] = run;
            LBAR();
            float off = 0.f, tot = 0.f;
#pragma unroll
            for (int s2 = 0; s2 < 8; ++s2) { const float t = TOT[s2 * 64 + k]; tot += t; if (d ? (s2 > sg) : (s2 < sg)) off += t; }
#pragma unroll
            for (int i = 0; i < 8; ++i) BC[(8 * sg + i) * 64 + k] = v[i] + off;
            if (sg == 0) { DEC[k] = __expf(tot); T1[k] = tot; }
            LBAR();
        }
        {
            const int t0 = 2 * pr, t1 = t0 + 1;
            float a0[8], a1[8];
            if (DK == 128) {
                unpack8(rq[0], a0); unpack8(rq[1], a1); const float qs = 0.08838834764831845f;
                v4u o0, o1; o0.x = pk2(a0[0] * qs, a0[1] * qs); o0.y = pk2(a0[2] * qs, a0[3] * qs); o0.z = pk2(a0[4] * qs, a0[5] * qs); o0.w = pk2(a0[6] * qs, a0[7] * qs);
                o1.x = pk2(a1[0] * qs, a1[1] * qs); o1.y = pk2(a1[2] * qs, a1[3] * qs); o1.z = pk2(a1[4] * qs, a1[5] * qs); o1.w = pk2(a1[6] * qs, a1[7] * qs);
                *(LAS v4u*)(L + O_QA + t0 * SQ + 16 * qkg) = o0; *(LAS v4u*)(L + O_QA + t1 * SQ + 16 * qkg) = o1;
                *(LAS v4u*)(L + O_KA + t0 * SQ + 16 * qkg) = rk[0]; *(LAS v4u*)(L + O_KA + t1 * SQ + 16 * qkg) = rk[1];
                unpack8(rk[0], a0); unpack8(rk[1], a1); const float e0 = EJ[t0], e1 = EJ[t1];
#pragma unroll
                for (int e = 0; e < 8; ++e) *(LAS unsigned*)(L + O_KET + (8 * qkg + e) * SJ + 4 * pr) = pk2(a0[e] * e0, a1[e] * e1);
            } else if (KIND == 0) {
                if (isq) { *(LAS v4u*)(L + O_QA + t0 * SQ + 16 * qkg) = rq[0]; *(LAS v4u*)(L + O_QA + t1 * SQ + 16 * qkg) = rq[1]; }
                else { *(LAS v4u*)(L + O_KA + t0 * SQ + 16 * qkg) = rq[0]; *(LAS v4u*)(L + O_KA + t1 * SQ + 16 * qkg) = rq[1];
                    unpack8(rq[0], a0); unpack8(rq[1], a1); const float e0 = EJ[t0], e1 = EJ[t1];
#pragma unroll
                    for (int e = 0; e < 8; ++e) *(LAS unsigned*)(L + O_KET + (8 * qkg + e) * SJ + 4 * pr) = pk2(a0[e] * e0, a1[e] * e1); }
            } else {
                unpack8(rq[0], a0); unpack8(rq[1], a1);
                float c0[8], c1[8];
                { const f32x4 x0 = *(const LAS f32x4*)(BC + t0 * 64 + 8 * qkg), x1 = *(const LAS f32x4*)(BC + t0 * 64 + 8 * qkg + 4), y0 = *(const LAS f32x4*)(BC + t1 * 64 + 8 * qkg), y1 = *(const LAS f32x4*)(BC + t1 * 64 + 8 * qkg + 4);
#pragma unroll
                  for (int e = 0; e < 4; ++e) { c0[e] = x0[e]; c0[4 + e] = x1[e]; c1[e] = y0[e]; c1[4 + e] = y1[e]; } }
                if (isq) { float q0[8], q1[8];
#pragma unroll
                    for (int e = 0; e < 8; ++e) { q0[e] = a0[e] * 0.125f * __expf(c0[e]); q1[e] = a1[e] * 0.125f * __expf(c1[e]); }
                    v4u o0, o1; o0.x = pk2(q0[0], q0[1]); o0.y = pk2(q0[2], q0[3]); o0.z = pk2(q0[4], q0[5]); o0.w = pk2(q0[6], q0[7]); o1.x = pk2(q1[0], q1[1]); o1.y = pk2(q1[2], q1[3]); o1.z = pk2(q1[4], q1[5]); o1.w = pk2(q1[6], q1[7]);
                    *(LAS v4u*)(L + O_QA + t0 * SQ + 16 * qkg) = o0; *(LAS v4u*)(L + O_QA + t1 * SQ + 16 * qkg) = o1;
                } else { float k0[8], k1[8];
#pragma unroll
                    for (int e = 0; e < 8; ++e) { k0[e] = a0[e] * __expf(-c0[e]); k1[e] = a1[e] * __expf(-c1[e]); }
                    v4u o0, o1; o0.x = pk2(k0[0], k0[1]); o0.y = pk2(k0[2], k0[3]); o0.z = pk2(k0[4], k0[5]); o0.w = pk2(k0[6], k0[7]); o1.x = pk2(k1[0], k1[1]); o1.y = pk2(k1[2], k1[3]); o1.z = pk2(k1[4], k1[5]); o1.w = pk2(k1[6], k1[7]);
                    *(LAS v4u*)(L + O_KA + t0 * SQ + 16 * qkg) = o0; *(LAS v4u*)(L + O_KA + t1 * SQ + 16 * qkg) = o1;
#pragma unroll
                    for (int e = 0; e < 8; ++e) { const float te = T1[8 * qkg + e]; *(LAS unsigned*)(L + O_KET + (8 * qkg + e) * SJ + 4 * pr) = pk2(a0[e] * __expf(te - c0[e]), a1[e] * __expf(te - c1[e])); } }
            }
            if (hasv) { unpack8(rv[0], a0); unpack8(rv[1], a1);
#pragma unroll
                for (int e = 0; e < 8; ++e) *(LAS unsigned*)(L + O_VT + (8 * grp + e) * SJ + 4 * pr) = pk2(a0[e], a1[e]); }
        }
        if (c + 1 < NCH) SCAN_PREFETCH(scan_chunk_row0(b, d, c + 1));
        LBAR();
#pragma unroll
        for (int s = 0; s < ST_PW; ++s) if (sti[s] >= 0) { const int kt = sti[s] % NKT, vt = sti[s] / NKT;
            if (KIND == 2) {
#pragma unroll
                for (int g = 0; g < 4; ++g) { const f32x4 dv = *(const LAS f32x4*)(DEC + 32 * kt + 8 * g + 4 * h);
#pragma unroll
                    for (int e = 0; e < 4; ++e) st[s][4 * g + e] *= dv[e]; }
            } else { const float dv = DEC[0];
#pragma unroll
                for (int i = 0; i < 16; ++i) st[s][i] *= dv; }
            mma_tile<4>(st[s], L + O_KET, SJ, 32 * kt, L + O_VT, SJ, 32 * vt, r, h); }
        if (p1i >= 0) { const int jt = p1i & 1, tt = p1i >> 1;
            f32x16 a;
#pragma unroll
            for (int i = 0; i < 16; ++i) a[i] = 0.f;
            mma_tile<DK / 16>(a, L + O_KA, SQ, 32 * jt, L + O_QA, SQ, 32 * tt, r, h);
            const int t = 32 * tt + r; const float t1v = (KIND == 2) ? 0.f : T1[t];
#pragma unroll
            for (int g = 0; g < 4; ++g) { const int jb = 32 * jt + 8 * g + 4 * h;
                f32x4 t2 = {0.f, 0.f, 0.f, 0.f}, t3 = {1.f, 1.f, 1.f, 1.f};
                if (KIND != 2) { t2 = *(const LAS f32x4*)(T2 + jb); if (KIND == 0) t3 = *(const LAS f32x4*)(T3 + jb); }
#pragma unroll
                for (int e = 0; e < 4; ++e) { const int j = jb + e; const bool keep = d ? (j >= t) : (j <= t);
                    const float wv = (KIND == 2) ? 1.f : __builtin_amdgcn_exp2f(t1v - t2[e]) * t3[e];
                    a[4 * g + e] = keep ? a[4 * g + e] * wv : 0.f; } }
            store_tile_T(a, L + O_AIM, SJ, 32 * tt, 32 * jt, r, h); }
        LBAR();
#pragma unroll
        for (int s = 0; s < OT_PW; ++s) if (oti[s] >= 0) { const int tt = oti[s] & 1, vt = oti[s] >> 1;
            f32x16 o1, o2;
#pragma unroll
            for (int i = 0; i < 16; ++i) { o1[i] = 0.f; o2[i] = 0.f; }
            mma_tile<4>(o1, L + O_AIM, SJ, 32 * tt, L + O_VT, SJ, 32 * vt, r, h);
            mma_tile<DK / 16>(o2, L + O_QA, SQ, 32 * tt, L + O_STI, SQ, 32 * vt, r, h);
#pragma unroll
            for (int g = 0; g < 4; ++g) { f32x4 ev = {1.f, 1.f, 1.f, 1.f}; if (KIND != 2) ev = *(const LAS f32x4*)(ET + 32 * tt + 8 * g + 4 * h);
#pragma unroll
                for (int e = 0; e < 4; ++e) { const int t = 32 * tt + 8 * g + 4 * h + e; const float o = o1[4 * g + e] + ev[e] * o2[4 * g + e];
                    if (KIND == 1 && vt == 4) { if (r == 0) DEN[(size_t)(row0 + t) * 4 + hd] = o; }
                    else YS[(size_t)(row0 + t) * D + ycol + 32 * vt + r] = o; } } }
        LBAR();
#pragma unroll
        for (int s = 0; s < ST_PW; ++s) if (sti[s] >= 0) { const int kt = sti[s] % NKT, vt = sti[s] / NKT; store_tile_T(st[s], L + O_STI, SQ, 32 * vt, 32 * kt, r, h); }
    }
#undef SCAN_PREFETCH
    LBAR();
}
__device__ __forceinline__ void scan_phase(Frame& F, int l) {
    for (int t = blockIdx.x; t < 192; t += F.G) {
        if (t < 128) scan_chunked<0>(F, l, t); else if (t < 160) scan_chunked<1>(F, l, t - 128); else scan_chunked<2>(F, l, t - 160);
    }
}
__device__ __forceinline__ void finish_phase(Frame& F, int l, int rows) {
    const bf16* P = (const bf16*)(F.ws + WS_BIG); const bf16* CV = (const bf16*)(F.ws + WS_CV); const float* Y0 = (const float*)(F.ws + WS_YS); const float* Y1 = Y0 + (size_t)M * D; bf16* ABR = (bf16*)(F.ws + WS_U);
    const float* DEN0 = (const float*)(F.ws + WS_DEN); const float* DEN1 = DEN0 + (size_t)M * 4;
    const float* dsk = F.in[I_SD] + l * 16; const float* snw = F.in[I_SNW] + l * 1024; const float* mnw = F.in[I_MNW] + l * 512; const float* gnw = F.in[I_GNW] + l * 512;
    for (int r = F.gw; r < rows; r += F.NGW) {
#pragma unroll
        for (int j = 0; j < 4; ++j) { const int c = 256 * j + 4 * F.lane; const f32x4 ya = *(const GAS f32x4*)(Y0 + (size_t)r * D + c), yb = *(const GAS f32x4*)(Y1 + (size_t)r * D + c);
            const v2u xw = *(const GAS v2u*)(CV + (size_t)r * CVW + c), zw = *(const GAS v2u*)(P + (size_t)r * NWIDE + PC_Z + c); const float ds = dsk[c >> 6];
            f32x4 y; y[0] = (ya[0] + yb[0] + ds * bflo(xw.x)) * silu_f(bflo(zw.x)); y[1] = (ya[1] + yb[1] + ds * bfhi(xw.x)) * silu_f(bfhi(zw.x));
            y[2] = (ya[2] + yb[2] + ds * bflo(xw.y)) * silu_f(bflo(zw.y)); y[3] = (ya[3] + yb[3] + ds * bfhi(xw.y)) * silu_f(bfhi(zw.y));
            const float ssq = wave_sum((y[0] * y[0] + y[1] * y[1]) + (y[2] * y[2] + y[3] * y[3])); const float rs = 1.f / sqrtf(ssq * (1.f / 256.f) + EPS);
            const f32x4 w = *(const GAS f32x4*)(snw + c); v2u o; o.x = pk2(y[0] * rs * w[0], y[1] * rs * w[1]); o.y = pk2(y[2] * rs * w[2], y[3] * rs * w[3]);
            *(GAS v2u*)(ABR + (size_t)r * D + c) = o; }
#pragma unroll
        for (int j = 0; j < 4; ++j) { const int cl = 256 * (j & 1) + 4 * F.lane, c = (j < 2 ? 1024 : 1536) + cl;
            const f32x4 ya = *(const GAS f32x4*)(Y0 + (size_t)r * D + c), yb = *(const GAS f32x4*)(Y1 + (size_t)r * D + c);
            const v2u gw = *(const GAS v2u*)(P + (size_t)r * NWIDE + (j < 2 ? PC_MO : PC_GR) + cl);
            f32x4 y = ya + yb;
            if (j < 2) { const int hd_ = cl >> 7; const float d0 = fmaxf(fabsf(DEN0[(size_t)r * 4 + hd_]), 1.0f), d1 = fmaxf(fabsf(DEN1[(size_t)r * 4 + hd_]), 1.0f); y = ya / d0 + yb / d1; }
            if (j < 2) { y[0] *= sigm_f(bflo(gw.x)); y[1] *= sigm_f(bfhi(gw.x)); y[2] *= sigm_f(bflo(gw.y)); y[3] *= sigm_f(bfhi(gw.y)); }
            const float mean = half_sum((y[0] + y[1]) + (y[2] + y[3])) * (1.f / 128.f); y = y - mean;
            const float var = half_sum((y[0] * y[0] + y[1] * y[1]) + (y[2] * y[2] + y[3] * y[3])) * (1.f / 128.f); const float rs = 1.f / sqrtf(var + EPS);
            const f32x4 w = *(const GAS f32x4*)((j < 2 ? mnw : gnw) + cl); y = y * rs * w;
            if (j >= 2) { y[0] *= silu_f(bflo(gw.x)); y[1] *= silu_f(bfhi(gw.x)); y[2] *= silu_f(bflo(gw.y)); y[3] *= silu_f(bfhi(gw.y)); }
            v2u o; o.x = pk2(y[0], y[1]); o.y = pk2(y[2], y[3]); *(GAS v2u*)(ABR + (size_t)r * D + c) = o; }
    }
}

constexpr int PH_PER_LAYER = 13, N_PHASES = 2 + PH_PER_LAYER * DEPTH;
__global__ void __launch_bounds__(NWAVES * 64, 2) mk_fwd(Args args) {
    extern __shared__ __attribute__((aligned(16))) unsigned char lds_[];
    LAS unsigned char* lds = (LAS unsigned char*)lds_;
    volatile LAS unsigned* MISC = (volatile LAS unsigned*)(lds + MISC_OFF);
    for (int u = threadIdx.x; u < (LDS_BYTES - LDSCTL_OFF) / 4; u += NWAVES * 64) ((LAS unsigned*)(lds + LDSCTL_OFF))[u] = 0u;
    __syncthreads();
    XcdBarrier bar; bar.bar = (unsigned*)(args.ws + WS_CTL) + CW_BAR; bar.x = 0; bar.st = nullptr;
    if (!MK_PER_PHASE) bar = xcd_barrier_post((unsigned*)(args.ws + WS_CTL) + CW_BAR, MISC + 8);
    const int lo = args.ph_lo, hi = args.ph_hi;
#define IN(k) (lo <= (k) && (k) < hi)
#define SEAM(k) do { if (IN(k) && IN((k) + 1)) xcd_barrier(bar); } while (0)
#define GEMM_CALL(EPI, Aptr, Bptr, Mr, Nn, Kk, LDA, LDB, ...) do { pg8::Gemm g{Aptr, Bptr, Mr, Nn, Kk, LDA, LDB}; pg8::StaticOrder S; S.init(Mr, Nn, F.G, (int)blockIdx.x); EPI E{__VA_ARGS__}; \
        pg8::gemm_phase<EPI, pg8::StaticOrder, PG8_ALIGN, PG8_SP2>(F.lds + RING_OFF, g, S, E); } while (0)
#define REP(bit) for (int rep_ = 0; rep_ < ((PROBE & (bit)) ? 2 : 1); ++rep_)
#define WSP(T, off) ((T*)(F.ws + (off)))

    if (IN(0)) { REP(128) { Frame F = mkframe(lds); mod_phase(F); } REP(8) { Frame F = mkframe(lds); convert_weights(F, 0); __syncthreads(); } } SEAM(0);
    if (IN(1)) { Frame F = mkframe(lds); modulate_rows(F, 0, 0, M); } SEAM(1);
    for (int l = 0; l < DEPTH; ++l) {
        const int pb = 2 + PH_PER_LAYER * l;
        const bool lastl = (l == DEPTH - 1);
        const int Mtail = lastl ? ML : M;
        if (IN(pb + 0)) REP(256) { Frame F = mkframe(lds); GEMM_CALL(pg8::EpiSwiGLU, WSP(bf16, WS_U), WSP(bf16, WS_WB + WB_FIN), M, NFF, D, D, D, WSP(bf16, WS_BIG), DFF); } SEAM(pb + 0);
        if (IN(pb + 1)) REP(512) { Frame F = mkframe(lds); GEMM_CALL(pg8::EpiBf16, WSP(bf16, WS_BIG), WSP(bf16, WS_WB + WB_FOUT), M, D, DFF, DFF, DFF, WSP(bf16, WS_Y), D); } SEAM(pb + 1);
        if (IN(pb + 2)) { if (PROBE & 16) { Frame F = mkframe(lds); ln_rows(F, l, 0, 0.5f, l == 0, 0, l, 1, true, false, M, true); } Frame F = mkframe(lds); ln_rows(F, l, 0, 0.5f, l == 0, 0, l, 1, true, false, M); } SEAM(pb + 2);
        if (IN(pb + 3)) REP(1024) { Frame F = mkframe(lds); GEMM_CALL(pg8::EpiInProj, WSP(bf16, WS_U), WSP(bf16, WS_WB + WB_WIN), M, NIN, D, D, D, WSP(bf16, WS_BIG), NWIDE, WSP(float, WS_PN), NWIDE / 256); } SEAM(pb + 3);
        if (IN(pb + 4)) { if (PROBE & 4) { Frame F = mkframe(lds); prep_phase(F, l, 1); } if (PROBE & 32) { Frame F = mkframe(lds); prep_phase(F, l, 2); } Frame F = mkframe(lds); prep_phase(F, l); } SEAM(pb + 4);
        if (IN(pb + 5)) REP(1) { Frame F = mkframe(lds); scan_phase(F, l); } SEAM(pb + 5);
        if (IN(pb + 6)) REP(64) { Frame F = mkframe(lds); finish_phase(F, l, Mtail); } SEAM(pb + 6);
        if (IN(pb + 7)) REP(2048) {
            { Frame F = mkframe(lds); const float* mb = F.in[I_MERGEB] + (size_t)l * 3 * D;
              GEMM_CALL(pg8::EpiBranch<0>, WSP(bf16, WS_U), WSP(bf16, WS_WB + WB_BRS), Mtail, D, 1024, D, 1024, WSP(bf16, WS_BIG) + PC_GATE, NWIDE, mb, WSP(float, WS_YS), WSP(bf16, WS_CV), D); }
            { Frame F = mkframe(lds); const float* mb = F.in[I_MERGEB] + (size_t)l * 3 * D + D;
              GEMM_CALL(pg8::EpiBranch<1>, WSP(bf16, WS_U) + 1024, WSP(bf16, WS_WB + WB_BRM), Mtail, D, 512, D, 512, WSP(bf16, WS_BIG) + PC_GATE + D, NWIDE, mb, WSP(float, WS_YS), WSP(bf16, WS_CV), D); }
            { Frame F = mkframe(lds); const float* mb = F.in[I_MERGEB] + (size_t)l * 3 * D + 2 * D;
              GEMM_CALL(pg8::EpiBranch<2>, WSP(bf16, WS_U) + 1536, WSP(bf16, WS_WB + WB_BRG), Mtail, D, 512, D, 512, WSP(bf16, WS_BIG) + PC_GATE + 2 * D, NWIDE, mb, WSP(float, WS_YS), WSP(bf16, WS_CV), D); }
        } SEAM(pb + 7);
        if (IN(pb + 8)) REP(4096) { Frame F = mkframe(lds); GEMM_CALL(pg8::EpiBf16, WSP(bf16, WS_CV), WSP(bf16, WS_WB + WB_OUT), Mtail, D, D, D, D, WSP(bf16, WS_Y), D); } SEAM(pb + 8);
        if (IN(pb + 9)) { if (PROBE & 16) { Frame F = mkframe(lds); ln_rows(F, l, 1, 1.0f, false, 1, l, 2, true, false, Mtail, true); } Frame F = mkframe(lds); ln_rows(F, l, 1, 1.0f, false, 1, l, 2, true, false, Mtail); } SEAM(pb + 9);
        if (IN(pb + 10)) REP(256) { Frame F = mkframe(lds); GEMM_CALL(pg8::EpiSwiGLU, WSP(bf16, WS_U), WSP(bf16, WS_WB + WB_FIN) + (size_t)NFF * D, Mtail, NFF, D, D, D, WSP(bf16, WS_BIG), DFF); } SEAM(pb + 10);
        if (IN(pb + 11)) REP(512) { Frame F = mkframe(lds); GEMM_CALL(pg8::EpiBf16, WSP(bf16, WS_BIG), WSP(bf16, WS_WB + WB_FOUT) + (size_t)D * DFF, Mtail, D, DFF, DFF, DFF, WSP(bf16, WS_Y), D); } SEAM(pb + 11);
        if (IN(pb + 12)) { if (PROBE & 16) { Frame F = mkframe(lds); ln_rows(F, l, 2, 0.5f, false, 2, lastl ? l : l + 1, 0, !lastl, lastl, Mtail, true); } Frame F = mkframe(lds); ln_rows(F, l, 2, 0.5f, false, 2, lastl ? l : l + 1, 0, !lastl, lastl, Mtail);
            if (!lastl) REP(8) { convert_weights(F, l + 1); __syncthreads(); } } SEAM(pb + 12);
    }
#undef IN
#undef SEAM
}

extern "C" void kernel_launch(void* const* d_in, const int* in_sizes, int n_in, void* d_out, int out_size, void* d_ws, size_t ws_size, hipStream_t stream) {
    static int grid = 0;
    if (grid == 0) {
        if (n_in != 29 || in_sizes[0] != ML * D || out_size != ML * D || ws_size < WS_END) { fprintf(stderr, "kernel_launch: unexpected shapes (n_in %d, out %d, ws %zu, need %zu); nothing launched\n", n_in, out_size, ws_size, (size_t)WS_END); grid = -1; return; }
        int dev = 0, cus = 0, per_cu = 0;
        if (hipGetDevice(&dev) != hipSuccess || hipDeviceGetAttribute(&cus, hipDeviceAttributeMultiprocessorCount, dev) != hipSuccess) { fprintf(stderr, "kernel_launch: device query failed\n"); grid = -1; return; }
        if (hipFuncSetAttribute((const void*)mk_fwd, hipFuncAttributeMaxDynamicSharedMemorySize, LDS_BYTES) != hipSuccess) { fprintf(stderr, "kernel_launch: hipFuncSetAttribute failed\n"); grid = -1; return; }
        if (hipOccupancyMaxActiveBlocksPerMultiprocessor(&per_cu, (const void*)mk_fwd, NWAVES * 64, LDS_BYTES) != hipSuccess || per_cu < 1)
            fprintf(stderr, "kernel_launch: note: occupancy query reports %d workgroups per CU\n", per_cu);
        (void)hipGetLastError();
        grid = cus;
    }
    if (grid < 0) return;
    if (hipMemsetAsync((char*)d_ws + WS_CTL, 0, CTL_ZERO_BYTES, stream) != hipSuccess) { fprintf(stderr, "kernel_launch: memset failed\n"); return; }
    Args a{};
    for (int i = 0; i < 29; ++i) a.in[i] = (const float*)d_in[i];
    a.out = (float*)d_out; a.ws = (unsigned char*)d_ws;
#if MK_PER_PHASE
    for (int ph = 0; ph < N_PHASES; ++ph) { a.ph_lo = ph; a.ph_hi = ph + 1; hipLaunchKernelGGL(mk_fwd, dim3(grid), dim3(NWAVES * 64), LDS_BYTES, stream, a); }
#else
    a.ph_lo = 0; a.ph_hi = N_PHASES;
    hipLaunchKernelGGL(mk_fwd, dim3(grid), dim3(NWAVES * 64), LDS_BYTES, stream, a);
#endif
    const hipError_t le = hipPeekAtLastError();
    if (le != hipSuccess) fprintf(stderr, "kernel_launch: launch failed: %s\n", hipGetErrorName(le));
}
```

Baseline: 9.176 ms.

## Split-K context FFN-out GEMMs, defer scan output stores, vectorize loads and packing

The FFN down-projection GEMM for the small context rows is split into four K-slices. These write fp32 partials that the following LayerNorm sums, which gives the many workgroups more tiles to run on a tall-K, short-M problem. The scan kernels keep each chunk's output tiles in registers and store them during the next chunk's prefetch, and the scans are spread over more tasks. The change also vectorizes the weight-transpose loads, uses the hardware bf16 pack instruction, batches LDS loads ahead of the MFMAs, and lets each wave handle two rows in modulate_rows. The cost is extra workspace for the partials, more register pressure in the scan, and a small rounding change from the new pack path.

```diff
diff --git a/kernel.hip b/kernel.hip
--- a/kernel.hip
+++ b/kernel.hip
@@ -21,7 +21,7 @@
 __host__ __device__ __forceinline__ void stage_rc(int b, int& R, int& C) { const int st = b / 1024, sb = b % 1024, swz = sb ^ (((sb >> 9) & 1) << 5); R = (st >> 1) * 16 + swz / 64; C = (st & 1) * 32 + (swz % 64) / 2; }
 __host__ __device__ __forceinline__ int perm32(int rho) { const int n = rho >> 4, i = rho & 15; return 8 * (i >> 2) + 4 * n + (i & 3); }
 
-struct Unit { int pm, pn; };
+struct Unit { int pm, pn, koff, part; };
 struct Gemm { const bf16_t* A; const bf16_t* Bt; int M, N, K, lda, ldb; };
 
 struct StaticOrder {
@@ -31,8 +31,15 @@
         const long L = (long)i * G + c; if (L >= nwg) return false;
         int wgid = (int)L; { const int q = nwg / NXCD, r = nwg % NXCD, xcd = wgid % NXCD, off = wgid / NXCD; wgid = (xcd < r ? xcd * (q + 1) : r * (q + 1) + (xcd - r) * q) + off; }
         const int nig = WGM * nN, gid = wgid / nig, fm = gid * WGM, gsz = (nM - fm) < WGM ? (nM - fm) : WGM;
-        u.pm = fm + ((wgid % nig) % gsz); u.pn = (wgid % nig) / gsz; return true;
-    }
+        u.pm = fm + ((wgid % nig) % gsz); u.pn = (wgid % nig) / gsz; u.koff = 0; u.part = 0; return true;
+    }
+    __device__ __forceinline__ void a_ready(const Unit&) const {}
+    __device__ __forceinline__ void done(const Unit&) const {}
+};
+struct PieceOrder {
+    int nN, np, KS, kslice_bytes, G, c;
+    __host__ __device__ void init(int M, int N, int KS_, int kslice_bytes_, int G_, int c_) { nN = N / BM; np = (M / BM) * nN * KS_; KS = KS_; kslice_bytes = kslice_bytes_; G = G_; c = c_; }
+    __host__ __device__ bool next(int i, Unit& u) const { const long L = (long)i * G + c; if (L >= np) return false; const int p = (int)L, t = p / KS, ks = p % KS; u.pm = t / nN; u.pn = t % nN; u.koff = ks * kslice_bytes; u.part = ks; return true; }
     __device__ __forceinline__ void a_ready(const Unit&) const {}
     __device__ __forceinline__ void done(const Unit&) const {}
 };
@@ -73,6 +80,31 @@
                     for (int j = 0; j < 4; ++j) { const float a = acc[ai][0][m][n][j], g = acc[ai][1][m][n][j]; o[n * 4 + j] = a * g * fsigmoid(g); }
                 u32x4 w; w.x = cvt_pk_bf16(o[0], o[1]); w.y = cvt_pk_bf16(o[2], o[3]); w.z = cvt_pk_bf16(o[4], o[5]); w.w = cvt_pk_bf16(o[6], o[7]);
                 *(u32x4*)rowp = w; }
+    }
+};
+struct EpiF32Part {
+    static constexpr bool PERM = true, AFTER_DRAIN = false;
+    float* C; int ldc; size_t part_stride;
+    __device__ __forceinline__ void operator()(const f32x4 (&acc)[2][2][4][2], const Unit& u, int wr, int wc, int fr, int fq) const {
+        const int row0 = u.pm * BM + wr * 64 + fr, col0 = u.pn * BM + wc * 32 + 8 * fq; float* base = C + (size_t)u.part * part_stride;
+#pragma unroll
+        for (int ai = 0; ai < 2; ++ai)
+#pragma unroll
+            for (int m = 0; m < 4; ++m) { float* rowp = base + (size_t)(row0 + ai * HALF + m * 16) * ldc + col0;
+#pragma unroll
+                for (int bj = 0; bj < 2; ++bj) { *(f32x4*)(rowp + bj * HALF) = acc[ai][bj][m][0]; *(f32x4*)(rowp + bj * HALF + 4) = acc[ai][bj][m][1]; } }
+    }
+};
+struct EpiNull {
+    static constexpr bool PERM = true, AFTER_DRAIN = false;
+    int dummy;
+    __device__ __forceinline__ void operator()(const f32x4 (&acc)[2][2][4][2], const Unit&, int, int, int, int) const {
+#pragma unroll
+        for (int ai = 0; ai < 2; ++ai)
+#pragma unroll
+            for (int m = 0; m < 4; ++m)
+#pragma unroll
+                for (int bj = 0; bj < 2; ++bj) { asm volatile("" :: "v"(acc[ai][bj][m][0]), "v"(acc[ai][bj][m][1])); }
     }
 };
 struct EpiInProj {
@@ -163,7 +195,7 @@
 #pragma unroll
                 for (int n = 0; n < 2; ++n) acc[a][b][m][n] = (f32x4){0.f, 0.f, 0.f, 0.f};
     bf16x8 At[4][2], B0[2][2], B1[2][2];
-    const char* cA = (const char*)g.A + (size_t)cur.pm * tstepA; const char* cB = (const char*)g.Bt + (size_t)cur.pn * tstepB;
+    const char* cA = (const char*)g.A + (size_t)cur.pm * tstepA + cur.koff; const char* cB = (const char*)g.Bt + (size_t)cur.pn * tstepB + cur.koff;
     S.a_ready(cur);
     if constexpr (SP2) {
         PG8_STAGE(PG8_SB(0, 0), cB, voffB); PG8_STAGE(PG8_SB(0, 1), cB + hstepB, voffB); PG8_STAGE(PG8_SA(0, 0), cA, voffA); PG8_STAGE(PG8_SA(0, 1), cA + hstepA, voffA);
@@ -180,7 +212,7 @@
     }
     for (;;) {
         const bool has_next = S.next(ui + 1, nxt);
-        const char* nA = has_next ? (const char*)g.A + (size_t)nxt.pm * tstepA : cA; const char* nB = has_next ? (const char*)g.Bt + (size_t)nxt.pn * tstepB : cB;
+        const char* nA = has_next ? (const char*)g.A + (size_t)nxt.pm * tstepA + nxt.koff : cA; const char* nB = has_next ? (const char*)g.Bt + (size_t)nxt.pn * tstepB + nxt.koff : cB;
         for (int t = 0; t < nt; t += 2) {
             const bool last = (t == nt - 2);
             const char* a1 = cA + (size_t)(t + 1) * kstep;
@@ -276,10 +308,11 @@
 constexpr size_t WS_DEN = WS_MLG + (size_t)M * 16 * 4;
 constexpr size_t WS_GD = 991 * MiB;
 constexpr size_t WS_YS = 1025 * MiB;
-constexpr size_t WS_END = 1297 * MiB;
+constexpr size_t WS_YP = 1297 * MiB;
+constexpr size_t WS_END = 1329 * MiB;
 static_assert(WS_H + (size_t)M * D * 4 <= WS_U && WS_U + (size_t)M * D * 2 <= WS_Y && WS_Y + (size_t)M * D * 2 <= WS_BIG && WS_BIG + (size_t)M * NWIDE * 2 <= WS_PN &&
               WS_PN + (size_t)M * 256 * 4 <= WS_CV && WS_CV + (size_t)M * CVW * 2 <= WS_DT && WS_DA + (size_t)M * 32 * 4 <= WS_MLG && WS_DEN + 2 * (size_t)M * 4 * 4 <= WS_GD &&
-              WS_GD + (size_t)M * 512 * 4 <= WS_YS && WS_YS + 2 * (size_t)M * D * 4 <= WS_END, "d_ws map");
+              WS_GD + (size_t)M * 512 * 4 <= WS_YS && WS_YS + 2 * (size_t)M * D * 4 <= WS_YP && WS_YP + 4 * (size_t)MC * D * 4 <= WS_END, "d_ws map");
 constexpr int CW_BAR = 4096;
 
 constexpr int RING_OFF = 0, RING_BYTES = 131072;
@@ -295,7 +328,7 @@
 #define LDS_WAIT() asm volatile("s_waitcnt lgkmcnt(0)" ::: "memory")
 #define VM_WAIT() asm volatile("s_waitcnt vmcnt(0)" ::: "memory")
 __device__ __forceinline__ unsigned f2bf(float f) { unsigned u = __builtin_bit_cast(unsigned, f); return (u + 0x7fffu + ((u >> 16) & 1u)) >> 16; }
-__device__ __forceinline__ unsigned pk2(float lo, float hi) { return f2bf(lo) | (f2bf(hi) << 16); }
+__device__ __forceinline__ unsigned pk2(float lo, float hi) { unsigned r; asm("v_cvt_pk_bf16_f32 %0, %1, %2" : "=v"(r) : "v"(lo), "v"(hi)); return r; }
 __device__ __forceinline__ float bflo(unsigned w) { return __uint_as_float(w << 16); }
 __device__ __forceinline__ float bfhi(unsigned w) { return __uint_as_float(w & 0xffff0000u); }
 __device__ __forceinline__ float silu_f(float x) { return x / (1.0f + __expf(-x)); }
@@ -393,9 +426,12 @@
 }
 
 __device__ __forceinline__ void tr_item(const float* W, int ldw, int k0, int c0, int ncols, bf16* WT, int ldt, int r0, LAS float* scr, int lane) {
-    const int n_ = lane & 31;
-#pragma unroll 8
-    for (int i = 0; i < 32; ++i) { const int kk = 2 * i + (lane >> 5); scr[kk * 33 + n_] = (n_ < ncols) ? W[(size_t)(k0 + kk) * ldw + c0 + n_] : 0.f; }
+    const int n4 = 4 * (lane & 7);
+    f32x4 v[8];
+#pragma unroll
+    for (int i = 0; i < 8; ++i) { const int kk = 8 * i + (lane >> 3); v[i] = (n4 < ncols) ? *(const GAS f32x4*)(W + (size_t)(k0 + kk) * ldw + c0 + n4) : (f32x4){0.f, 0.f, 0.f, 0.f}; }
+#pragma unroll
+    for (int i = 0; i < 8; ++i) { const int kk = 8 * i + (lane >> 3); LAS float* d = scr + kk * 33 + n4; d[0] = v[i][0]; d[1] = v[i][1]; d[2] = v[i][2]; d[3] = v[i][3]; }
     LDS_WAIT(); asm volatile("" ::: "memory");
     const int c = lane & 7;
 #pragma unroll
@@ -460,43 +496,57 @@
 }
 __device__ __forceinline__ void modulate_rows(Frame& F, int l, int k, int rows) {
     const float* MOD = (const float*)(F.ws + WS_MOD); bf16* U = (bf16*)(F.ws + WS_U);
-    for (int r = F.gw; r < rows; r += F.NGW) {
-        const int b = r < ML ? r / SEQ : NB;
-        const float* hp = r < ML ? F.in[I_X] + (size_t)r * D : F.in[I_CTX] + (size_t)(r - ML) * D;
-        const float* mA = MOD + (size_t)(l * 5 + b) * NMOD + (3 * k + 1) * D; const float* mB = MOD + (size_t)(l * 5 + b) * NMOD + (3 * k) * D;
-#pragma unroll
-        for (int j = 0; j < 8; ++j) { const int c = 4 * F.lane + 256 * j; const f32x4 h = *(const GAS f32x4*)(hp + c), a = *(const GAS f32x4*)(mA + c), bb = *(const GAS f32x4*)(mB + c);
-            const f32x4 u = h * (1.0f + a) + bb; v2u w; w.x = pk2(u[0], u[1]); w.y = pk2(u[2], u[3]); *(GAS v2u*)(U + (size_t)r * D + c) = w; }
-    }
-}
-__device__ __forceinline__ void ln_rows(Frame& F, int l, int k, float gate_scale, bool hin_input, int ln_idx, int lnx, int kn, bool write_u, bool final_out, int rows, bool dummy = false) {
-    const float* MOD = (const float*)(F.ws + WS_MOD); bf16* U = (bf16*)(F.ws + (dummy ? WS_YS + 136 * MiB : WS_U)); const bf16* Y = (const bf16*)(F.ws + WS_Y); const float* H = (const float*)(F.ws + WS_H); float* HO = (float*)(F.ws + (dummy ? WS_YS : WS_H));
-    const float* lg = F.in[I_LNG] + (size_t)(l * 3 + ln_idx) * D; const float* lb = F.in[I_LNB] + (size_t)(l * 3 + ln_idx) * D;
     for (int rr = F.gw; rr < rows; rr += 2 * F.NGW) {
-        f32x4 t[2][8]; float s[2] = {0.f, 0.f}; int rw[2], bw[2];
-#pragma unroll
-        for (int q = 0; q < 2; ++q) { const int r = rr + q * F.NGW; rw[q] = r; const int rc = r < rows ? r : rr; const int b = rc < ML ? rc / SEQ : NB; bw[q] = b;
-            const float* hp = hin_input ? (rc < ML ? F.in[I_X] + (size_t)rc * D : F.in[I_CTX] + (size_t)(rc - ML) * D) : H + (size_t)rc * D;
-            const float* mg = MOD + (size_t)(l * 5 + b) * NMOD + (3 * k + 2) * D;
-#pragma unroll
-            for (int j = 0; j < 8; ++j) { const int c = 4 * F.lane + 256 * j; const f32x4 h = *(const GAS f32x4*)(hp + c), g = *(const GAS f32x4*)(mg + c); const v2u yw = *(const GAS v2u*)(Y + (size_t)rc * D + c);
-                f32x4 y; y[0] = bflo(yw.x); y[1] = bfhi(yw.x); y[2] = bflo(yw.y); y[3] = bfhi(yw.y);
-                t[q][j] = ALPHA * h + (gate_scale * g) * y; s[q] += (t[q][j][0] + t[q][j][1]) + (t[q][j][2] + t[q][j][3]); } }
-#pragma unroll
-        for (int q = 0; q < 2; ++q) { const int r = rw[q]; if (r >= rows) continue; const int b = bw[q];
+        f32x4 u[2][8];
+#pragma unroll
+        for (int q = 0; q < 2; ++q) { const int r0 = rr + q * F.NGW, r = r0 < rows ? r0 : rr; const int b = r < ML ? r / SEQ : NB;
+            const float* hp = r < ML ? F.in[I_X] + (size_t)r * D : F.in[I_CTX] + (size_t)(r - ML) * D;
+            const float* mA = MOD + (size_t)(l * 5 + b) * NMOD + (3 * k + 1) * D; const float* mB = MOD + (size_t)(l * 5 + b) * NMOD + (3 * k) * D;
+#pragma unroll
+            for (int j = 0; j < 8; ++j) { const int c = 4 * F.lane + 256 * j; const f32x4 h = *(const GAS f32x4*)(hp + c), a = *(const GAS f32x4*)(mA + c), bb = *(const GAS f32x4*)(mB + c); u[q][j] = h * (1.0f + a) + bb; } }
+#pragma unroll
+        for (int q = 0; q < 2; ++q) { const int r = rr + q * F.NGW; if (r >= rows) continue;
+#pragma unroll
+            for (int j = 0; j < 8; ++j) { const int c = 4 * F.lane + 256 * j; v2u w; w.x = pk2(u[q][j][0], u[q][j][1]); w.y = pk2(u[q][j][2], u[q][j][3]); *(GAS v2u*)(U + (size_t)r * D + c) = w; } }
+    }
+}
+struct LnArgs { int l, k, ln_idx, lnx, kn; float gate_scale; bool hin_input, write_u, final_out, dummy; };
+template <int NR, bool PARTS> __device__ __forceinline__ void ln_span(Frame& F, const LnArgs a, int rlo, int rhi) {
+    const float* YP = (const float*)(F.ws + WS_YP);
+    const float* MOD = (const float*)(F.ws + WS_MOD); bf16* U = (bf16*)(F.ws + (a.dummy ? WS_YS + 136 * MiB : WS_U)); const bf16* Y = (const bf16*)(F.ws + WS_Y); const float* H = (const float*)(F.ws + WS_H); float* HO = (float*)(F.ws + (a.dummy ? WS_YS : WS_H));
+    const float* lg = F.in[I_LNG] + (size_t)(a.l * 3 + a.ln_idx) * D; const float* lb = F.in[I_LNB] + (size_t)(a.l * 3 + a.ln_idx) * D;
+    for (int rr = rlo + F.gw; rr < rhi; rr += NR * F.NGW) {
+        f32x4 t[NR][8]; float s[NR]; int rw[NR], bw[NR];
+#pragma unroll
+        for (int q = 0; q < NR; ++q) { s[q] = 0.f; const int r = rr + q * F.NGW; rw[q] = r; const int rc = r < rhi ? r : rr; const int b = rc < ML ? rc / SEQ : NB; bw[q] = b;
+            const float* hp = a.hin_input ? (rc < ML ? F.in[I_X] + (size_t)rc * D : F.in[I_CTX] + (size_t)(rc - ML) * D) : H + (size_t)rc * D;
+            const float* mg = MOD + (size_t)(a.l * 5 + b) * NMOD + (3 * a.k + 2) * D;
+#pragma unroll
+            for (int j = 0; j < 8; ++j) { const int c = 4 * F.lane + 256 * j; const f32x4 h = *(const GAS f32x4*)(hp + c), g = *(const GAS f32x4*)(mg + c);
+                f32x4 y;
+                if (PARTS) { const float* yp = YP + (size_t)(rc - ML) * D + c; y = (*(const GAS f32x4*)yp + *(const GAS f32x4*)(yp + (size_t)MC * D)) + (*(const GAS f32x4*)(yp + 2 * (size_t)MC * D) + *(const GAS f32x4*)(yp + 3 * (size_t)MC * D)); }
+                else { const v2u yw = *(const GAS v2u*)(Y + (size_t)rc * D + c); y[0] = bflo(yw.x); y[1] = bfhi(yw.x); y[2] = bflo(yw.y); y[3] = bfhi(yw.y); }
+                t[q][j] = ALPHA * h + (a.gate_scale * g) * y; s[q] += (t[q][j][0] + t[q][j][1]) + (t[q][j][2] + t[q][j][3]); } }
+#pragma unroll
+        for (int q = 0; q < NR; ++q) { const int r = rw[q]; if (r >= rhi) continue; const int b = bw[q];
             const float mean = wave_sum(s[q]) * (1.f / D); float s2 = 0.f;
 #pragma unroll
             for (int j = 0; j < 8; ++j) { t[q][j] = t[q][j] - mean; s2 += (t[q][j][0] * t[q][j][0] + t[q][j][1] * t[q][j][1]) + (t[q][j][2] * t[q][j][2] + t[q][j][3] * t[q][j][3]); }
             const float rstd = 1.f / sqrtf(wave_sum(s2) * (1.f / D) + EPS);
-            const float* mA = MOD + (size_t)(lnx * 5 + b) * NMOD + (3 * kn + 1) * D; const float* mB = MOD + (size_t)(lnx * 5 + b) * NMOD + (3 * kn) * D;
+            const float* mA = MOD + (size_t)(a.lnx * 5 + b) * NMOD + (3 * a.kn + 1) * D; const float* mB = MOD + (size_t)(a.lnx * 5 + b) * NMOD + (3 * a.kn) * D;
 #pragma unroll
             for (int j = 0; j < 8; ++j) { const int c = 4 * F.lane + 256 * j; const f32x4 g = *(const GAS f32x4*)(lg + c), be = *(const GAS f32x4*)(lb + c);
                 const f32x4 o = t[q][j] * rstd * g + be;
-                if (final_out && !dummy) { if (r < ML) *(GAS f32x4*)(F.out + (size_t)r * D + c) = o; }
+                if (a.final_out && !a.dummy) { if (r < ML) *(GAS f32x4*)(F.out + (size_t)r * D + c) = o; }
                 else *(GAS f32x4*)(HO + (size_t)r * D + c) = o;
-                if (write_u) { const f32x4 a = *(const GAS f32x4*)(mA + c), bb = *(const GAS f32x4*)(mB + c); const f32x4 u = o * (1.0f + a) + bb;
+                if (a.write_u) { const f32x4 av = *(const GAS f32x4*)(mA + c), bb = *(const GAS f32x4*)(mB + c); const f32x4 u = o * (1.0f + av) + bb;
                     v2u w; w.x = pk2(u[0], u[1]); w.y = pk2(u[2], u[3]); *(GAS v2u*)(U + (size_t)r * D + c) = w; } } }
     }
+}
+__device__ __forceinline__ void ln_rows(Frame& F, int l, int k, float gate_scale, bool hin_input, int ln_idx, int lnx, int kn, bool write_u, bool final_out, int rows, bool dummy = false, bool ctx_parts = false) {
+    const LnArgs a{l, k, ln_idx, lnx, kn, gate_scale, hin_input, write_u, final_out, dummy};
+    ln_span<2, false>(F, a, 0, rows < ML ? rows : ML);
+    if (rows > ML) { if (ctx_parts) ln_span<1, true>(F, a, ML, rows); else ln_span<1, false>(F, a, ML, rows); }
 }
 __device__ __forceinline__ void prep_phase(Frame& F, int l, int mode = 3) {
     const bf16* P = (const bf16*)(F.ws + WS_BIG); bf16* CV = (bf16*)(F.ws + WS_CV); const float* PN = (const float*)(F.ws + WS_PN);
@@ -571,10 +621,15 @@
 typedef short bf16x8v __attribute__((ext_vector_type(8)));
 __device__ __forceinline__ void unpack8(const v4u w, float (&o)[8]) { o[0] = bflo(w.x); o[1] = bfhi(w.x); o[2] = bflo(w.y); o[3] = bfhi(w.y); o[4] = bflo(w.z); o[5] = bfhi(w.z); o[6] = bflo(w.w); o[7] = bfhi(w.w); }
 template <int KS> __device__ __forceinline__ void mma_tile(f32x16& acc, const LAS unsigned char* A, int sa, int rA, const LAS unsigned char* B, int sb, int rB, int r, int h) {
-#pragma unroll
-    for (int s = 0; s < KS; ++s) { const int kb = (16 * s + 8 * h) * 2;
-        const bf16x8v a = *(const LAS bf16x8v*)(A + (rA + r) * sa + kb), b = *(const LAS bf16x8v*)(B + (rB + r) * sb + kb);
-        acc = __builtin_amdgcn_mfma_f32_32x32x16_bf16(a, b, acc, 0, 0, 0); }
+    const LAS unsigned char* ap = A + (rA + r) * sa + 16 * h; const LAS unsigned char* bp = B + (rB + r) * sb + 16 * h;
+#pragma unroll
+    for (int s0 = 0; s0 < KS; s0 += 4) {
+        bf16x8v a[4], b[4];
+#pragma unroll
+        for (int s = 0; s < 4; ++s) if (s0 + s < KS) { a[s] = *(const LAS bf16x8v*)(ap + 32 * (s0 + s)); b[s] = *(const LAS bf16x8v*)(bp + 32 * (s0 + s)); }
+#pragma unroll
+        for (int s = 0; s < 4; ++s) if (s0 + s < KS) acc = __builtin_amdgcn_mfma_f32_32x32x16_bf16(a[s], b[s], acc, 0, 0, 0);
+    }
 }
 __device__ __forceinline__ void store_tile_T(const f32x16& acc, LAS unsigned char* img, int stride, int row0, int k0, int r, int h) {
 #pragma unroll
@@ -591,7 +646,7 @@
     const int lc = c - CTXL / 64; return b * SEQ + 64 * (d ? SEQ / 64 - 1 - lc : lc);
 }
 template <int KIND> __device__ __forceinline__ void scan_chunked(Frame& F, int l, int task) {
-    constexpr int DK = KIND == 1 ? 128 : 64, NVT = KIND == 0 ? 2 : (KIND == 1 ? 5 : 4), DVR = KIND == 0 ? 64 : 128, NKT = DK / 32;
+    constexpr int DK = KIND == 1 ? 128 : 64, NVT = KIND == 0 ? 2 : (KIND == 1 ? 3 : 4), DVR = KIND == 2 ? 128 : 64, NKT = DK / 32;
     constexpr int NST = NKT * NVT, NOT = 2 * NVT, ST_PW = (NST + 7) / 8, OT_PW = (NOT + 7) / 8;
     constexpr int SQ = (DK + 8) * 2, SJ = 144;
     constexpr int O_QA = 0, O_KA = O_QA + 64 * SQ, O_VT = O_KA + 64 * SQ, O_KET = O_VT + NVT * 32 * SJ, O_AIM = O_KET + DK * SJ, O_STI = O_AIM + 64 * SJ, O_TAB = O_STI + NVT * 32 * SQ;
@@ -603,12 +658,13 @@
     int tid_ = F.tid; asm volatile("" : "+v"(tid_));
     const int tid = tid_, lane = tid & 63, w = __builtin_amdgcn_readfirstlane(tid >> 6), r = lane & 31, h = lane >> 5;
     int b, d, hd;
-    if (KIND == 0) { b = task >> 5; d = (task >> 4) & 1; hd = task & 15; } else { b = task >> 3; d = (task >> 2) & 1; hd = task & 3; }
+    int vh = 0;
+    if (KIND == 0) { b = task >> 5; d = (task >> 4) & 1; hd = task & 15; } else if (KIND == 1) { b = task >> 4; d = (task >> 3) & 1; hd = (task >> 1) & 3; vh = task & 1; } else { b = task >> 3; d = (task >> 2) & 1; hd = task & 3; }
     const bf16* CV = (const bf16*)(F.ws + WS_CV); const bf16* P = (const bf16*)(F.ws + WS_BIG);
     float* YS = (float*)(F.ws + WS_YS) + (size_t)d * M * D; float* DEN = (float*)(F.ws + WS_DEN) + (size_t)d * M * 4;
     const bf16 *qsrc, *ksrc, *vsrc; int qpitch, vpitch, ycol;
     if (KIND == 0) { qsrc = CV + 1280 + (hd >> 2) * 64; ksrc = CV + 1024 + (hd >> 2) * 64; vsrc = CV + hd * 64; qpitch = CVW; vpitch = CVW; ycol = hd * 64; }
-    else if (KIND == 1) { qsrc = CV + 1536 + hd * 128; ksrc = CV + 2048 + hd * 128; vsrc = P + PC_MV + hd * 128; qpitch = CVW; vpitch = NWIDE; ycol = 1024 + hd * 128; }
+    else if (KIND == 1) { qsrc = CV + 1536 + hd * 128; ksrc = CV + 2048 + hd * 128; vsrc = P + PC_MV + hd * 128 + vh * 64; qpitch = CVW; vpitch = NWIDE; ycol = 1024 + hd * 128 + vh * 64; }
     else { qsrc = P + PC_GQ + hd * 64; ksrc = P + PC_GK + hd * 64; vsrc = P + PC_GV + hd * 128; qpitch = NWIDE; vpitch = NWIDE; ycol = 1536 + hd * 128; }
     const float* sc1; float aneg = 0.f;
     if (KIND == 0) { sc1 = (const float*)(F.ws + WS_DT) + d * 16 + hd; aneg = -__expf(F.in[I_SALOG][l * 32 + d * 16 + hd]); }
@@ -630,7 +686,7 @@
 #pragma unroll
         for (int i = 0; i < 16; ++i) st[s][i] = 0.f;
     for (int i = tid; i < NVT * 32 * SQ / 4; i += NWAVES * 64) ((LAS unsigned*)(L + O_STI))[i] = 0u;
-    if (KIND == 1) for (int i = tid; i < 32 * SJ / 4; i += NWAVES * 64) ((LAS unsigned*)(L + O_VT + 128 * SJ))[i] = (i < SJ / 4) ? 0x3f803f80u : 0u;
+    if (KIND == 1) for (int i = tid; i < 32 * SJ / 4; i += NWAVES * 64) ((LAS unsigned*)(L + O_VT + 64 * SJ))[i] = (i < SJ / 4) ? 0x3f803f80u : 0u;
     v4u rq[2], rk[2], rv[2]; float rs1 = 0.f, rs2 = 0.f; f32x4 rg[4];
     constexpr int NCH = (CTXL + SEQ) / 64;
 #define SCAN_PREFETCH(ROW0) do { const size_t r0_ = (size_t)((ROW0) + 2 * pr), r1_ = r0_ + 1; \
@@ -640,6 +696,11 @@
         if (KIND != 2) { if (w == 0) { rs1 = sc1[(size_t)((ROW0) + lane) * (KIND == 0 ? 32 : 16)]; if (KIND == 1) rs2 = sc1[(size_t)((ROW0) + lane) * 16 + 4]; } } \
         else if (grp < 8) { rg[0] = *(const GAS f32x4*)(gdsrc + r0_ * 512 + 8 * grp); rg[1] = *(const GAS f32x4*)(gdsrc + r0_ * 512 + 8 * grp + 4); rg[2] = *(const GAS f32x4*)(gdsrc + r1_ * 512 + 8 * grp); rg[3] = *(const GAS f32x4*)(gdsrc + r1_ * 512 + 8 * grp + 4); } \
     } while (0)
+    f32x16 ohold[OT_PW]; int orow0 = 0;
+#define SCAN_STORE_OUT() do { _Pragma("unroll") for (int s = 0; s < OT_PW; ++s) if (oti[s] >= 0) { const int tt = oti[s] & 1, vt = oti[s] >> 1; \
+        _Pragma("unroll") for (int i = 0; i < 16; ++i) { const int t = 32 * tt + (i & 3) + 8 * (i >> 2) + 4 * h; \
+            if (KIND == 1 && vt == 2) { if (r == 0 && vh == 0) DEN[(size_t)(orow0 + t) * 4 + hd] = ohold[s][i]; } \
+            else YS[(size_t)(orow0 + t) * D + ycol + 32 * vt + r] = ohold[s][i]; } } } while (0)
     SCAN_PREFETCH(scan_chunk_row0(b, d, 0));
     LBAR();
     for (int c = 0; c < NCH; ++c) {
@@ -715,6 +776,7 @@
                 for (int e = 0; e < 8; ++e) *(LAS unsigned*)(L + O_VT + (8 * grp + e) * SJ + 4 * pr) = pk2(a0[e], a1[e]); }
         }
         if (c + 1 < NCH) SCAN_PREFETCH(scan_chunk_row0(b, d, c + 1));
+        if (c > 0) SCAN_STORE_OUT();
         LBAR();
 #pragma unroll
         for (int s = 0; s < ST_PW; ++s) if (sti[s] >= 0) { const int kt = sti[s] % NKT, vt = sti[s] / NKT;
@@ -753,19 +815,22 @@
 #pragma unroll
             for (int g = 0; g < 4; ++g) { f32x4 ev = {1.f, 1.f, 1.f, 1.f}; if (KIND != 2) ev = *(const LAS f32x4*)(ET + 32 * tt + 8 * g + 4 * h);
 #pragma unroll
-                for (int e = 0; e < 4; ++e) { const int t = 32 * tt + 8 * g + 4 * h + e; const float o = o1[4 * g + e] + ev[e] * o2[4 * g + e];
-                    if (KIND == 1 && vt == 4) { if (r == 0) DEN[(size_t)(row0 + t) * 4 + hd] = o; }
-                    else YS[(size_t)(row0 + t) * D + ycol + 32 * vt + r] = o; } } }
+                for (int e = 0; e < 4; ++e) ohold[s][4 * g + e] = o1[4 * g + e] + ev[e] * o2[4 * g + e]; } }
+        orow0 = row0;
         LBAR();
 #pragma unroll
         for (int s = 0; s < ST_PW; ++s) if (sti[s] >= 0) { const int kt = sti[s] % NKT, vt = sti[s] / NKT; store_tile_T(st[s], L + O_STI, SQ, 32 * vt, 32 * kt, r, h); }
     }
+    SCAN_STORE_OUT();
 #undef SCAN_PREFETCH
+#undef SCAN_STORE_OUT
     LBAR();
 }
 __device__ __forceinline__ void scan_phase(Frame& F, int l) {
-    for (int t = blockIdx.x; t < 192; t += F.G) {
-        if (t < 128) scan_chunked<0>(F, l, t); else if (t < 160) scan_chunked<1>(F, l, t - 128); else scan_chunked<2>(F, l, t - 160);
+    for (int t = blockIdx.x; t < 224; t += F.G) {
+        if (t < 128) { scan_chunked<0>(F, l, t); if (PROBE & 8192) scan_chunked<0>(F, l, t); }
+        else if (t < 192) { scan_chunked<1>(F, l, t - 128); if (PROBE & 16384) scan_chunked<1>(F, l, t - 128); }
+        else { scan_chunked<2>(F, l, t - 192); if (PROBE & 32768) scan_chunked<2>(F, l, t - 192); }
     }
 }
 __device__ __forceinline__ void finish_phase(Frame& F, int l, int rows) {
@@ -810,6 +875,8 @@
 #define SEAM(k) do { if (IN(k) && IN((k) + 1)) xcd_barrier(bar); } while (0)
 #define GEMM_CALL(EPI, Aptr, Bptr, Mr, Nn, Kk, LDA, LDB, ...) do { pg8::Gemm g{Aptr, Bptr, Mr, Nn, Kk, LDA, LDB}; pg8::StaticOrder S; S.init(Mr, Nn, F.G, (int)blockIdx.x); EPI E{__VA_ARGS__}; \
         pg8::gemm_phase<EPI, pg8::StaticOrder, PG8_ALIGN, PG8_SP2>(F.lds + RING_OFF, g, S, E); } while (0)
+#define PIECE_CALL(Aptr, Bptr, Mr, Nn, Kslice, LDA, LDB, KS, ...) do { pg8::Gemm g{Aptr, Bptr, Mr, Nn, Kslice, LDA, LDB}; pg8::PieceOrder S; S.init(Mr, Nn, KS, (Kslice) * 2, F.G, (int)blockIdx.x); pg8::EpiF32Part E{__VA_ARGS__}; \
+        pg8::gemm_phase<pg8::EpiF32Part, pg8::PieceOrder, PG8_ALIGN, PG8_SP2>(F.lds + RING_OFF, g, S, E); } while (0)
 #define REP(bit) for (int rep_ = 0; rep_ < ((PROBE & (bit)) ? 2 : 1); ++rep_)
 #define WSP(T, off) ((T*)(F.ws + (off)))
 
@@ -819,9 +886,10 @@
         const int pb = 2 + PH_PER_LAYER * l;
         const bool lastl = (l == DEPTH - 1);
         const int Mtail = lastl ? ML : M;
-        if (IN(pb + 0)) REP(256) { Frame F = mkframe(lds); GEMM_CALL(pg8::EpiSwiGLU, WSP(bf16, WS_U), WSP(bf16, WS_WB + WB_FIN), M, NFF, D, D, D, WSP(bf16, WS_BIG), DFF); } SEAM(pb + 0);
-        if (IN(pb + 1)) REP(512) { Frame F = mkframe(lds); GEMM_CALL(pg8::EpiBf16, WSP(bf16, WS_BIG), WSP(bf16, WS_WB + WB_FOUT), M, D, DFF, DFF, DFF, WSP(bf16, WS_Y), D); } SEAM(pb + 1);
-        if (IN(pb + 2)) { if (PROBE & 16) { Frame F = mkframe(lds); ln_rows(F, l, 0, 0.5f, l == 0, 0, l, 1, true, false, M, true); } Frame F = mkframe(lds); ln_rows(F, l, 0, 0.5f, l == 0, 0, l, 1, true, false, M); } SEAM(pb + 2);
+        if (IN(pb + 0)) { if (PROBE & 65536) { Frame F = mkframe(lds); GEMM_CALL(pg8::EpiNull, WSP(bf16, WS_U), WSP(bf16, WS_WB + WB_FIN), M, NFF, D, D, D, 0); } REP(256) { Frame F = mkframe(lds); GEMM_CALL(pg8::EpiSwiGLU, WSP(bf16, WS_U), WSP(bf16, WS_WB + WB_FIN), M, NFF, D, D, D, WSP(bf16, WS_BIG), DFF); } } SEAM(pb + 0);
+        if (IN(pb + 1)) REP(512) { { Frame F = mkframe(lds); GEMM_CALL(pg8::EpiBf16, WSP(bf16, WS_BIG), WSP(bf16, WS_WB + WB_FOUT), ML, D, DFF, DFF, DFF, WSP(bf16, WS_Y), D); }
+            { Frame F = mkframe(lds); PIECE_CALL(WSP(bf16, WS_BIG) + (size_t)ML * DFF, WSP(bf16, WS_WB + WB_FOUT), MC, D, DFF / 4, DFF, DFF, 4, WSP(float, WS_YP), D, (size_t)MC * D); } } SEAM(pb + 1);
+        if (IN(pb + 2)) { if (PROBE & 16) { Frame F = mkframe(lds); ln_rows(F, l, 0, 0.5f, l == 0, 0, l, 1, true, false, M, true, true); } Frame F = mkframe(lds); ln_rows(F, l, 0, 0.5f, l == 0, 0, l, 1, true, false, M, false, true); } SEAM(pb + 2);
         if (IN(pb + 3)) REP(1024) { Frame F = mkframe(lds); GEMM_CALL(pg8::EpiInProj, WSP(bf16, WS_U), WSP(bf16, WS_WB + WB_WIN), M, NIN, D, D, D, WSP(bf16, WS_BIG), NWIDE, WSP(float, WS_PN), NWIDE / 256); } SEAM(pb + 3);
         if (IN(pb + 4)) { if (PROBE & 4) { Frame F = mkframe(lds); prep_phase(F, l, 1); } if (PROBE & 32) { Frame F = mkframe(lds); prep_phase(F, l, 2); } Frame F = mkframe(lds); prep_phase(F, l); } SEAM(pb + 4);
         if (IN(pb + 5)) REP(1) { Frame F = mkframe(lds); scan_phase(F, l); } SEAM(pb + 5);
@@ -837,8 +905,9 @@
         if (IN(pb + 8)) REP(4096) { Frame F = mkframe(lds); GEMM_CALL(pg8::EpiBf16, WSP(bf16, WS_CV), WSP(bf16, WS_WB + WB_OUT), Mtail, D, D, D, D, WSP(bf16, WS_Y), D); } SEAM(pb + 8);
         if (IN(pb + 9)) { if (PROBE & 16) { Frame F = mkframe(lds); ln_rows(F, l, 1, 1.0f, false, 1, l, 2, true, false, Mtail, true); } Frame F = mkframe(lds); ln_rows(F, l, 1, 1.0f, false, 1, l, 2, true, false, Mtail); } SEAM(pb + 9);
         if (IN(pb + 10)) REP(256) { Frame F = mkframe(lds); GEMM_CALL(pg8::EpiSwiGLU, WSP(bf16, WS_U), WSP(bf16, WS_WB + WB_FIN) + (size_t)NFF * D, Mtail, NFF, D, D, D, WSP(bf16, WS_BIG), DFF); } SEAM(pb + 10);
-        if (IN(pb + 11)) REP(512) { Frame F = mkframe(lds); GEMM_CALL(pg8::EpiBf16, WSP(bf16, WS_BIG), WSP(bf16, WS_WB + WB_FOUT) + (size_t)D * DFF, Mtail, D, DFF, DFF, DFF, WSP(bf16, WS_Y), D); } SEAM(pb + 11);
-        if (IN(pb + 12)) { if (PROBE & 16) { Frame F = mkframe(lds); ln_rows(F, l, 2, 0.5f, false, 2, lastl ? l : l + 1, 0, !lastl, lastl, Mtail, true); } Frame F = mkframe(lds); ln_rows(F, l, 2, 0.5f, false, 2, lastl ? l : l + 1, 0, !lastl, lastl, Mtail);
+        if (IN(pb + 11)) REP(512) { { Frame F = mkframe(lds); GEMM_CALL(pg8::EpiBf16, WSP(bf16, WS_BIG), WSP(bf16, WS_WB + WB_FOUT) + (size_t)D * DFF, ML, D, DFF, DFF, DFF, WSP(bf16, WS_Y), D); }
+            if (!lastl) { Frame F = mkframe(lds); PIECE_CALL(WSP(bf16, WS_BIG) + (size_t)ML * DFF, WSP(bf16, WS_WB + WB_FOUT) + (size_t)D * DFF, MC, D, DFF / 4, DFF, DFF, 4, WSP(float, WS_YP), D, (size_t)MC * D); } } SEAM(pb + 11);
+        if (IN(pb + 12)) { if (PROBE & 16) { Frame F = mkframe(lds); ln_rows(F, l, 2, 0.5f, false, 2, lastl ? l : l + 1, 0, !lastl, lastl, Mtail, true, true); } Frame F = mkframe(lds); ln_rows(F, l, 2, 0.5f, false, 2, lastl ? l : l + 1, 0, !lastl, lastl, Mtail, false, true);
             if (!lastl) REP(8) { convert_weights(F, l + 1); __syncthreads(); } } SEAM(pb + 12);
     }
 #undef IN
```

New measurement: 8.741 ms. 4.7% less time.
